# Optimization experiments

Measured on AMD Instinct MI355X. Metric: run time of the kernel, lower is better.

## Reference

```python
"""Two layers of a hybrid diffusion / flow-matching backbone over latent tokens with a context prefix.

Inputs:
  x      (BATCH, SEQ, D_MODEL)      noisy latent tokens on a grid (row = t // GRID_W, col = t % GRID_W)
  c      (BATCH, D_MODEL)           per-sample conditioning vector (timestep + pooled condition)
  ctx    (BATCH, CTX_LEN, D_MODEL)  un-noised context tokens (prefix of the same trunk)
  c_ctx  (D_MODEL,)                 learned constant modulation vector for context tokens
  per-layer weights stacked on a leading DEPTH axis.
Output: latent stream (BATCH, SEQ, D_MODEL).

Each layer: sandwich RMSNorm + adaLN modulation around ONE parallel mixer sub-layer whose single
combined input projection feeds four token mixers (short gated conv, multi-head latent attention,
2-D neighbourhood attention, Fourier mixing), each widened with a SiLU gate path, projected to
D_MODEL, merged by per-channel sigmoid gates and passed through one output projection.
"""
import jax, jax.numpy as jnp
from jax import lax
import numpy as np

D_MODEL = 2048
BATCH = 4
SEQ = 2048
DEPTH = 2

GRID_W = 64
CTX_LEN = 256
CONV_W = 1024
CONV_K = 3
MLA_HEADS = 8
MLA_NOPE = 128
MLA_ROPE = 64
MLA_V = 128
Q_LORA = 512
KV_LORA = 256
MLA_W = MLA_HEADS * MLA_V
MLA_SCALE = (MLA_NOPE + MLA_ROPE) ** -0.5
NA_HEADS = 16
NA_HD = 64
NA_W = NA_HEADS * NA_HD
NA_KH = 8
NA_KW = 16
NA_SCALE = NA_HD ** -0.5
FNET_GROUPS = 4
FNET_GW = 256
FNET_W = FNET_GROUPS * FNET_GW

N_BRANCH = 4
Q_BLOCK = 128
ROPE_THETA = 10000.0
EPS = 1e-6
IN_WIDTHS = (KV_LORA + MLA_ROPE, NA_W, NA_W, Q_LORA, NA_W, CONV_W, CONV_W, CONV_W, FNET_W,
             CONV_W, MLA_W, NA_W, FNET_W, N_BRANCH * D_MODEL)
KV_COLS = KV_LORA + MLA_ROPE + 2 * NA_W
N_IN = sum(IN_WIDTHS)


def _split(h, widths):
    offs = np.cumsum(widths)[:-1].tolist()
    return jnp.split(h, offs, axis=-1)


def _rmsnorm(x, g):
    xf = x.astype(jnp.float32)
    y = xf * lax.rsqrt(jnp.mean(xf * xf, axis=-1, keepdims=True) + EPS)
    return (y * g.astype(jnp.float32)).astype(x.dtype)


def _heads(t, h, d):
    return t.reshape(t.shape[0], t.shape[1], h, d)


def _axial_rope(x):
    n = x.shape[1]
    nf = MLA_ROPE // 4
    t = jnp.arange(n, dtype=jnp.int32)
    pos = jnp.stack([t // GRID_W, t % GRID_W], axis=-1).astype(jnp.float32)
    inv = ROPE_THETA ** (-jnp.arange(nf, dtype=jnp.float32) / nf)
    ang = pos[:, :, None] * inv
    cos = jnp.cos(ang)[None, :, None]
    sin = jnp.sin(ang)[None, :, None]
    xr = x.astype(jnp.float32).reshape(x.shape[:-1] + (2, 2, nf))
    a, b = xr[..., 0, :], xr[..., 1, :]
    out = jnp.stack([a * cos - b * sin, a * sin + b * cos], axis=-2)
    return out.reshape(x.shape).astype(x.dtype)


def _dense_attention(q, k, v, scale):
    b, s, h, d = q.shape
    nb = s // Q_BLOCK
    qb = q.reshape(b, nb, Q_BLOCK, h, d).swapaxes(0, 1)

    def one(qi):
        sc = jnp.einsum('bqhd,bkhd->bhqk', qi, k, preferred_element_type=jnp.float32) * scale
        p = jax.nn.softmax(sc, axis=-1).astype(v.dtype)
        return jnp.einsum('bhqk,bkhv->bqhv', p, v)

    out = lax.map(one, qb)
    return out.swapaxes(0, 1).reshape(b, s, h, v.shape[-1])


def _neighbourhood_attention(q, k, v, kc, vc, rpb):
    b, s, h, d = q.shape
    rows = s // GRID_W
    kh = min(NA_KH, rows)
    kw = NA_KW
    qg = q.reshape(b, rows, GRID_W, h, d).swapaxes(0, 1)
    kg = k.reshape(b, rows, GRID_W, h, d)
    vg = v.reshape(b, rows, GRID_W, h, d)
    row_start = jnp.clip(jnp.arange(rows, dtype=jnp.int32) - kh // 2, 0, rows - kh)
    cols = jnp.arange(GRID_W, dtype=jnp.int32)
    col_idx = jnp.clip(cols - kw // 2, 0, GRID_W - kw)[:, None] + jnp.arange(kw, dtype=jnp.int32)
    col_off = col_idx - cols[:, None] + (NA_KW - 1)

    def one(args):
        r, qr = args
        rs = row_start[r]
        kn = lax.dynamic_slice_in_dim(kg, rs, kh, axis=1)[:, :, col_idx]
        vn = lax.dynamic_slice_in_dim(vg, rs, kh, axis=1)[:, :, col_idx]
        row_off = rs + jnp.arange(kh, dtype=jnp.int32) - r + (NA_KH - 1)
        bias = rpb[:, row_off[None, :, None], col_off[:, None, :]].astype(jnp.float32)
        s_nb = jnp.einsum('bchd,bicjhd->bhcij', qr, kn, preferred_element_type=jnp.float32) * NA_SCALE + bias
        s_cx = jnp.einsum('bchd,bkhd->bhck', qr, kc, preferred_element_type=jnp.float32) * NA_SCALE
        logits = jnp.concatenate([s_nb.reshape(b, h, GRID_W, kh * kw), s_cx], axis=-1)
        p = jax.nn.softmax(logits, axis=-1).astype(v.dtype)
        p_nb = p[..., :kh * kw].reshape(b, h, GRID_W, kh, kw)
        p_cx = p[..., kh * kw:]
        return (jnp.einsum('bhcij,bicjhd->bchd', p_nb, vn)
                + jnp.einsum('bhck,bkhd->bchd', p_cx, vc))

    out = lax.map(one, (jnp.arange(rows, dtype=jnp.int32), qg))
    return out.swapaxes(0, 1).reshape(b, s, h * d)


def _short_conv(z, w):
    return lax.conv_general_dilated(z, w.astype(z.dtype)[:, None, :], (1,),
                                    [(CONV_K // 2, CONV_K // 2)],
                                    dimension_numbers=('NWC', 'WIO', 'NWC'),
                                    feature_group_count=z.shape[-1])


def _fourier(v):
    b, n, _ = v.shape
    f = jnp.fft.fft2(v.astype(jnp.float32).reshape(b, n, FNET_GROUPS, FNET_GW), axes=(1, 3), norm='ortho')
    return f.real.reshape(b, n, FNET_W).astype(v.dtype)


def _mla_kv(h, g_kv, w_ukv, rotate):
    b, n, _ = h.shape
    c_kv, k_r = _split(h, (KV_LORA, MLA_ROPE))
    kv = (_rmsnorm(c_kv, g_kv) @ w_ukv).reshape(b, n, MLA_HEADS, MLA_NOPE + MLA_V)
    k_nope, v = _split(kv, (MLA_NOPE, MLA_V))
    k_r = k_r[:, :, None, :]
    if rotate:
        k_r = _axial_rope(k_r)
    k = jnp.concatenate([k_nope, jnp.broadcast_to(k_r, (b, n, MLA_HEADS, MLA_ROPE))], axis=-1)
    return k, v


def _mla_q(h, g_q, w_uq, rotate):
    b, n, _ = h.shape
    q = (_rmsnorm(h, g_q) @ w_uq).reshape(b, n, MLA_HEADS, MLA_NOPE + MLA_ROPE)
    q_nope, q_r = _split(q, (MLA_NOPE, MLA_ROPE))
    if rotate:
        q_r = _axial_rope(q_r)
    return jnp.concatenate([q_nope, q_r], axis=-1)


def _combine(parts, mla_o, na_o, conv_w, w_p_conv, w_p_mla, w_p_na, w_p_fnet, w_out):
    cb, cc, cx, fv, g_cv, g_ml, g_na, g_fn, mg = parts[5:]
    conv_o = cb * _short_conv(cc * cx, conv_w)
    fn_o = _fourier(fv)
    b, n, _ = mg.shape
    gates = jax.nn.sigmoid(mg).reshape(b, n, N_BRANCH, D_MODEL)
    branches = ((conv_o, g_cv, w_p_conv), (mla_o, g_ml, w_p_mla), (na_o, g_na, w_p_na), (fn_o, g_fn, w_p_fnet))
    m = gates[:, :, 0] * ((conv_o * jax.nn.silu(g_cv)) @ w_p_conv)
    for i in range(1, N_BRANCH):
        o, g, w = branches[i]
        m = m + gates[:, :, i] * ((o * jax.nn.silu(g)) @ w)
    return m @ w_out


def _layer(xc, xl, c, c_ctx, g_pre, g_post, w_ada, b_ada, w_in, g_q, g_kv, w_uq, w_ukv,
           conv_w, na_rpb, w_p_conv, w_p_mla, w_p_na, w_p_fnet, w_out, ctx_out):
    shl, scl, gtl = jnp.split(jax.nn.silu(c) @ w_ada + b_ada, 3, axis=-1)
    shc, scc, gtc = jnp.split(jax.nn.silu(c_ctx) @ w_ada + b_ada, 3, axis=-1)
    ul = _rmsnorm(xl, g_pre) * (1 + scl[:, None]) + shl[:, None]
    uc = _rmsnorm(xc, g_pre) * (1 + scc) + shc
    b, s, _ = xl.shape

    pl = _split(ul @ w_in, IN_WIDTHS)
    if ctx_out:
        pc = _split(uc @ w_in, IN_WIDTHS)
    else:
        pc = _split(uc @ w_in[:, :KV_COLS], IN_WIDTHS[:3])

    kc_m, vc_m = _mla_kv(pc[0], g_kv, w_ukv, False)
    kc_n = _heads(pc[1], NA_HEADS, NA_HD)
    vc_n = _heads(pc[2], NA_HEADS, NA_HD)

    kl_m, vl_m = _mla_kv(pl[0], g_kv, w_ukv, True)
    ql_m = _mla_q(pl[3], g_q, w_uq, True)
    mla_l = _dense_attention(ql_m, jnp.concatenate([kc_m, kl_m], axis=1),
                             jnp.concatenate([vc_m, vl_m], axis=1), MLA_SCALE).reshape(b, s, MLA_W)
    na_l = _neighbourhood_attention(_heads(pl[4], NA_HEADS, NA_HD), _heads(pl[1], NA_HEADS, NA_HD),
                                    _heads(pl[2], NA_HEADS, NA_HD), kc_n, vc_n, na_rpb)
    yl = _combine(pl, mla_l, na_l, conv_w, w_p_conv, w_p_mla, w_p_na, w_p_fnet, w_out)
    xl_new = xl + gtl[:, None] * _rmsnorm(yl, g_post)

    if not ctx_out:
        return None, xl_new
    qc_m = _mla_q(pc[3], g_q, w_uq, False)
    mla_c = _dense_attention(qc_m, kc_m, vc_m, MLA_SCALE).reshape(xc.shape[0], xc.shape[1], MLA_W)
    na_c = _dense_attention(_heads(pc[4], NA_HEADS, NA_HD), kc_n, vc_n, NA_SCALE).reshape(xc.shape[0], xc.shape[1], NA_W)
    yc = _combine(pc, mla_c, na_c, conv_w, w_p_conv, w_p_mla, w_p_na, w_p_fnet, w_out)
    xc_new = xc + gtc * _rmsnorm(yc, g_post)
    return xc_new, xl_new


def setup_inputs(seed: int = 0) -> dict:
    key = jax.random.key(seed)
    ks = jax.random.split(key, 20)

    def nrm(k, shape, scale):
        return jax.random.normal(k, shape, jnp.float32) * scale

    return {
        'x': nrm(ks[0], (BATCH, SEQ, D_MODEL), 1.0),
        'c': nrm(ks[1], (BATCH, D_MODEL), 1.0),
        'ctx': nrm(ks[2], (BATCH, CTX_LEN, D_MODEL), 1.0),
        'c_ctx': nrm(ks[3], (D_MODEL,), 1.0),
        'g_pre': 1.0 + nrm(ks[4], (DEPTH, D_MODEL), 0.05),
        'g_post': 1.0 + nrm(ks[5], (DEPTH, D_MODEL), 0.05),
        'w_ada': nrm(ks[6], (DEPTH, D_MODEL, 3 * D_MODEL), 0.5 * D_MODEL ** -0.5),
        'b_ada': nrm(ks[7], (DEPTH, 3 * D_MODEL), 0.02),
        'w_in': nrm(ks[8], (DEPTH, D_MODEL, N_IN), D_MODEL ** -0.5),
        'g_q': 1.0 + nrm(ks[9], (DEPTH, Q_LORA), 0.05),
        'g_kv': 1.0 + nrm(ks[10], (DEPTH, KV_LORA), 0.05),
        'w_uq': nrm(ks[11], (DEPTH, Q_LORA, MLA_HEADS * (MLA_NOPE + MLA_ROPE)), Q_LORA ** -0.5),
        'w_ukv': nrm(ks[12], (DEPTH, KV_LORA, MLA_HEADS * (MLA_NOPE + MLA_V)), KV_LORA ** -0.5),
        'conv_w': nrm(ks[13], (DEPTH, CONV_K, CONV_W), CONV_K ** -0.5),
        'na_rpb': nrm(ks[14], (DEPTH, NA_HEADS, 2 * NA_KH - 1, 2 * NA_KW - 1), 0.1),
        'w_p_conv': nrm(ks[15], (DEPTH, CONV_W, D_MODEL), CONV_W ** -0.5),
        'w_p_mla': nrm(ks[16], (DEPTH, MLA_W, D_MODEL), MLA_W ** -0.5),
        'w_p_na': nrm(ks[17], (DEPTH, NA_W, D_MODEL), NA_W ** -0.5),
        'w_p_fnet': nrm(ks[18], (DEPTH, FNET_W, D_MODEL), FNET_W ** -0.5),
        'w_out': nrm(ks[19], (DEPTH, D_MODEL, D_MODEL), D_MODEL ** -0.5),
    }


def reference(x, c, ctx, c_ctx, g_pre, g_post, w_ada, b_ada, w_in, g_q, g_kv, w_uq, w_ukv,
              conv_w, na_rpb, w_p_conv, w_p_mla, w_p_na, w_p_fnet, w_out):
    xl, xc = x, ctx
    for i in range(DEPTH):
        xc, xl = _layer(xc, xl, c, c_ctx, g_pre[i], g_post[i], w_ada[i], b_ada[i], w_in[i],
                        g_q[i], g_kv[i], w_uq[i], w_ukv[i], conv_w[i], na_rpb[i],
                        w_p_conv[i], w_p_mla[i], w_p_na[i], w_p_fnet[i], w_out[i],
                        i < DEPTH - 1)
    return xl
```

## Files before the change

kernel.hip:

```cpp
#include <hip/hip_runtime.h>
#include <hip/hip_cooperative_groups.h>
#include <cstdio>
#include <cstdint>
namespace cg = cooperative_groups;
#ifndef PROBE_DUP
#define PROBE_DUP -1
#endif

#define GAS __attribute__((address_space(1)))
typedef unsigned short bf16_t;
typedef GAS bf16_t gbf;
typedef GAS float gf32;
typedef GAS unsigned char gu8;
typedef float f32x4 __attribute__((ext_vector_type(4)));
typedef unsigned u32x4 __attribute__((ext_vector_type(4)));
typedef unsigned u32x2 __attribute__((ext_vector_type(2)));

constexpr int DM = 2048, NB = 4, SEQ = 2048, CTXL = 256, DEPTH = 2;
constexpr int NLAT = NB * SEQ, NCTX = NB * CTXL, NROW = NLAT + NCTX;
constexpr int N_IN = 20288, NP = 20480;
constexpr int PP = 12288 + 64;
constexpr int KP2 = DM + 64;
constexpr int KP1 = 1024 + 64;
constexpr int KP4 = 4096 + 64;
constexpr int C_CKV = 0, C_KR = 256, C_NAK = 512, C_NAV = 1536, C_QL = 2560, C_NAQ = 3072, C_CB = 4096, C_CC = 5120, C_CX = 6144, C_FV = 7168,
              C_GCV = 8192, C_GML = 9216, C_GNA = 10240, C_GFN = 11264, C_MG = 12288;
constexpr int KVC_P = 2560;
constexpr int KMW = 1536, VMW = 1024, QMW = 1536, ABW = 4160;
constexpr float EPS = 1e-6f;
constexpr float LOG2E = 1.4426950408889634f;
constexpr float QSCALE = 0.07216878364870322f * LOG2E;
constexpr float NASCALE = 0.125f * LOG2E;
constexpr int NTHREADS = 512, NWAVES = 8;
constexpr int LDS_BYTES = 147456;

constexpr size_t al256(size_t x) { return (x + 255) / 256 * 256; }
constexpr size_t WS_WIN = 0;
constexpr size_t WS_WUKV = WS_WIN + al256((size_t)2 * NP * KP2 * 2);
constexpr size_t WS_WUQ = WS_WUKV + al256((size_t)2 * 2048 * 256 * 2);
constexpr size_t WS_WP = WS_WUQ + al256((size_t)2 * 1536 * 512 * 2);
constexpr size_t WS_WO = WS_WP + al256((size_t)2 * 4 * 2048 * KP1 * 2);
constexpr size_t WS_MOD = WS_WO + al256((size_t)2 * 2048 * KP2 * 2);
constexpr size_t WS_ROPE = WS_MOD + al256((size_t)2 * 5 * 6144 * 4);
constexpr size_t WS_DC = WS_ROPE + al256((size_t)64 * 16 * 2 * 4);
constexpr size_t WS_DN = WS_DC + al256((size_t)512 * 256 * 2);
constexpr size_t WS_DNC = WS_DN + al256((size_t)2048 * KP4 * 2);
constexpr size_t WS_U = WS_DNC + al256((size_t)256 * 512 * 2);
constexpr size_t WS_P = WS_U + al256((size_t)NROW * KP2 * 2);
constexpr size_t WS_KM = WS_P + al256((size_t)NROW * PP * 2);
constexpr size_t WS_VM = WS_KM + al256((size_t)NROW * KMW * 2);
constexpr size_t WS_QM = WS_VM + al256((size_t)NROW * VMW * 2);
constexpr size_t WS_AB = WS_QM + al256((size_t)NROW * QMW * 2);
constexpr size_t WS_GT = WS_AB + al256((size_t)NROW * ABW * 2);
constexpr size_t WS_GTC = WS_GT + al256((size_t)4 * 1024 * KP4 * 2);
constexpr size_t WS_MF = WS_GTC + al256((size_t)4 * 1024 * 512 * 2);
constexpr size_t WS_MB = WS_MF + al256((size_t)NROW * DM * 4);
constexpr size_t WS_Y = WS_MB + al256((size_t)NROW * KP2 * 2);
constexpr size_t WS_RKV = WS_Y + al256((size_t)NROW * DM * 4);
constexpr size_t WS_RQ = WS_RKV + al256((size_t)NROW * 4);
constexpr size_t WS_XL = WS_RQ + al256((size_t)NROW * 4);
constexpr size_t WS_NK = WS_XL + al256((size_t)NROW * DM * 4);
constexpr size_t WS_NV = WS_NK + al256((size_t)NROW * 1024 * 2);
constexpr size_t WS_NQ = WS_NV + al256((size_t)NROW * 1024 * 2);
constexpr size_t WS_MG = WS_NQ + al256((size_t)NROW * 1024 * 2);
constexpr size_t WS_SSQ = WS_MG + al256((size_t)4 * NROW * DM * 2);
constexpr size_t WS_BAR = WS_SSQ + al256((size_t)NCTX * 8 * 4);
constexpr size_t WS_END = WS_BAR + 16384;

struct Params { const gf32* in[20]; gf32* out; gu8* ws; };
enum { I_X = 0, I_C, I_CTX, I_CCTX, I_GPRE, I_GPOST, I_WADA, I_BADA, I_WIN, I_GQ, I_GKV, I_WUQ, I_WUKV, I_CONVW, I_RPB, I_WPC, I_WPM, I_WPN, I_WPF, I_WOUT };

__device__ __forceinline__ size_t hm_row(int r, int h, int NH) {
    return r < NLAT ? (size_t)(((r >> 11) * NH + h) * SEQ + (r & (SEQ - 1))) : (size_t)NB * NH * SEQ + (size_t)((((r - NLAT) >> 8) * NH + h) * CTXL + ((r - NLAT) & (CTXL - 1)));
}

__device__ __forceinline__ size_t mg_off(int z, int r, int c) { return ((((size_t)z * (NROW / 256) + (r >> 8)) * (DM / 256) + (c >> 8)) * 256 + (r & 255)) * 256 + (c & 255); }

__device__ __forceinline__ unsigned f2bf(float f) { unsigned u = __builtin_bit_cast(unsigned, f); return (u + 0x7fffu + ((u >> 16) & 1u)) >> 16; }
typedef float f32x2_t __attribute__((ext_vector_type(2))); typedef __bf16 bf16x2_t __attribute__((ext_vector_type(2)));
__device__ __forceinline__ unsigned pk2(float lo, float hi) { f32x2_t v = {lo, hi}; bf16x2_t b = __builtin_convertvector(v, bf16x2_t); return __builtin_bit_cast(unsigned, b); }
__device__ __forceinline__ float bf2f(unsigned short b) { return __builtin_bit_cast(float, (unsigned)b << 16); }
__device__ __forceinline__ float bflo(unsigned w) { return __builtin_bit_cast(float, w << 16); }
__device__ __forceinline__ float bfhi(unsigned w) { return __builtin_bit_cast(float, w & 0xffff0000u); }
__device__ __forceinline__ u32x2 pk4(f32x4 v) { u32x2 r; r.x = pk2(v[0], v[1]); r.y = pk2(v[2], v[3]); return r; }
__device__ __forceinline__ u32x4 pk8(f32x4 a, f32x4 b) { u32x4 r; r.x = pk2(a[0], a[1]); r.y = pk2(a[2], a[3]); r.z = pk2(b[0], b[1]); r.w = pk2(b[2], b[3]); return r; }
__device__ __forceinline__ void unpk8(u32x4 w, f32x4& a, f32x4& b) { a = (f32x4){bflo(w.x), bfhi(w.x), bflo(w.y), bfhi(w.y)}; b = (f32x4){bflo(w.z), bfhi(w.z), bflo(w.w), bfhi(w.w)}; }
__device__ __forceinline__ f32x4 unpk4(u32x2 w) { return (f32x4){bflo(w.x), bfhi(w.x), bflo(w.y), bfhi(w.y)}; }
__device__ __forceinline__ float sigmoidf_(float x) { return __builtin_amdgcn_rcpf(1.0f + __builtin_amdgcn_exp2f(x * -LOG2E)); }
__device__ __forceinline__ float siluf_(float x) { return x * __builtin_amdgcn_rcpf(1.0f + __builtin_amdgcn_exp2f(x * -LOG2E)); }
__device__ __forceinline__ float wave_sum(float v) {
#pragma unroll
    for (int o = 1; o < 64; o <<= 1) v += __shfl_xor(v, o);
    return v;
}
__device__ __forceinline__ float wave_max(float v) {
#pragma unroll
    for (int o = 1; o < 64; o <<= 1) v = fmaxf(v, __shfl_xor(v, o));
    return v;
}

typedef __attribute__((address_space(4))) const unsigned char* kargp_t;
__device__ __forceinline__ kargp_t karg_op() { kargp_t k = (kargp_t)__builtin_amdgcn_kernarg_segment_ptr(); asm volatile("" : "+s"(k)); return k; }
__device__ __forceinline__ const gf32* pin(int i) { return *(const gf32* const __attribute__((address_space(4)))*)(karg_op() + 8 * i); }
__device__ __forceinline__ gf32* pout() { return *(gf32* const __attribute__((address_space(4)))*)(karg_op() + 8 * 20); }
__device__ __forceinline__ gu8* wsb() { return *(gu8* const __attribute__((address_space(4)))*)(karg_op() + 8 * 21); }
__device__ __forceinline__ int tid_op() { int t = threadIdx.x; asm volatile("" : "+v"(t)); return t; }

struct GemmJob { const gbf* A; int lda; const gbf* Bt; int ldb; int M, N, K; };

#define LAS __attribute__((address_space(3)))
typedef short bf16x8 __attribute__((ext_vector_type(8)));
namespace fg {
constexpr int BM = 256, BK = 64, HALF = 128, HTB = HALF * BK * 2, STAGE_BYTES = 8 * HTB, NXCD = 8, WGM = 4;
__device__ __forceinline__ int lds_byte(int r, int c) { const int st = (r >> 4) * 2 + (c >> 5), rr = r & 15, cc = c & 31, ob = rr * 64 + cc * 2; return st * 1024 + (ob ^ (((ob >> 9) & 1) << 5)); }
__device__ __forceinline__ void stage_rc(int b, int& R, int& C) { const int st = b / 1024, sb = b % 1024, swz = sb ^ (((sb >> 9) & 1) << 5); R = (st >> 1) * 16 + swz / 64; C = (st & 1) * 32 + (swz % 64) / 2; }
__device__ __forceinline__ int perm32(int rho) { const int n = rho >> 4, i = rho & 15; return 8 * (i >> 2) + 4 * n + (i & 3); }
struct Unit { const GAS char* A; const GAS char* B; int pm, pn, z; };
template <class Map> struct Sched {
    Map map; int nM, nN, nz, G, c;
    __device__ __forceinline__ bool next(int i, Unit& u) const {
        const int per = nM * nN, nwg = per * nz; const long L = (long)i * G + c; if (L >= nwg) return false;
        int wgid = (int)L; { const int q = nwg / NXCD, r = nwg % NXCD, xcd = wgid % NXCD, off = wgid / NXCD; wgid = (xcd < r ? xcd * (q + 1) : r * (q + 1) + (xcd - r) * q) + off; }
        const int z = wgid / per, w = wgid % per;
        const int nig = WGM * nN, gidx = w / nig, fm = gidx * WGM, gsz = (nM - fm) < WGM ? (nM - fm) : WGM;
        u.pm = fm + ((w % nig) % gsz); u.pn = (w % nig) / gsz; u.z = z; u.A = (const GAS char*)map.a(z, u.pm); u.B = (const GAS char*)map.b(z, u.pn); return true;
    }
};
template <class Epi, class S_>
__device__ __forceinline__ void gemm(LAS unsigned char* lds, int lda, int ldb, int K, const S_& S, const Epi& E) {
    const int tid = tid_op(), wid = __builtin_amdgcn_readfirstlane(tid >> 6), lane = tid & 63, wr = wid >> 2, wc = wid & 3, fr = lane & 15, fq = lane >> 4;
    int Kop = K; asm volatile("" : "+s"(Kop));
    const int nt = Kop / BK;
    unsigned voffA[2], voffB[2];
#pragma unroll
    for (int i = 0; i < 2; ++i) { int R, C; stage_rc(tid * 16 + i * 8192, R, C); const int Rb = Epi::PERM ? ((R & ~31) + perm32(R & 31)) : R;
        voffA[i] = (unsigned)(R * lda + C) * 2u; voffB[i] = (unsigned)(Rb * ldb + C) * 2u; }
    const size_t kstep = (size_t)(BK * 2);
    const size_t hstepA = (size_t)HALF * lda * 2, hstepB = (size_t)HALF * ldb * 2;
    const unsigned ldsw = (unsigned)wid * 1024u;
    const int aoff = lds_byte(wr * 64 + fr, fq * 8), boff = lds_byte(wc * 32 + fr, fq * 8);
#define FG_SA(b, h) (((b) * 2 + (h)) * HTB)
#define FG_SB(b, h) ((4 + (b) * 2 + (h)) * HTB)
#define FG_STAGE(bufoff, gbase, voff) do { _Pragma("unroll") for (int _i = 0; _i < 2; ++_i) \
        __builtin_amdgcn_global_load_lds((const GAS unsigned*)((const GAS char*)(gbase) + (voff)[_i]), (LAS unsigned*)(lds + (bufoff) + ldsw + _i * 8192), 16, 0, 0); } while (0)
#define FG_LDA(dst, b, h) do { _Pragma("unroll") for (int m = 0; m < 4; ++m) _Pragma("unroll") for (int k = 0; k < 2; ++k) dst[m][k] = *(const LAS bf16x8*)(lds + FG_SA(b, h) + aoff + m * 2048 + k * 1024); } while (0)
#define FG_LDB(dst, b, h) do { _Pragma("unroll") for (int n = 0; n < 2; ++n) _Pragma("unroll") for (int k = 0; k < 2; ++k) dst[n][k] = *(const LAS bf16x8*)(lds + FG_SB(b, h) + boff + n * 2048 + k * 1024); } while (0)
#define FG_MMA(ai, bj, At, Bt) do { __builtin_amdgcn_s_setprio(1); _Pragma("unroll") for (int m = 0; m < 4; ++m) _Pragma("unroll") for (int n = 0; n < 2; ++n) _Pragma("unroll") for (int k = 0; k < 2; ++k) \
        acc[ai][bj][m][n] = __builtin_amdgcn_mfma_f32_16x16x32_bf16(Bt[n][k], At[m][k], acc[ai][bj][m][n], 0, 0, 0); __builtin_amdgcn_s_setprio(0); } while (0)
#define FG_WAIT_V(n) asm volatile("s_waitcnt vmcnt(" #n ")" ::: "memory")
#define FG_WAIT_L(n) asm volatile("s_waitcnt lgkmcnt(" #n ")" ::: "memory")
#define FG_BAR __builtin_amdgcn_s_barrier()
#define FG_SCHED __builtin_amdgcn_sched_barrier(0)
    Unit cur, nxt; int ui = 0;
    if (!S.next(0, cur)) return;
    f32x4 acc[2][2][4][2];
#pragma unroll
    for (int a = 0; a < 2; ++a)
#pragma unroll
        for (int b = 0; b < 2; ++b)
#pragma unroll
            for (int m = 0; m < 4; ++m)
#pragma unroll
                for (int n = 0; n < 2; ++n) acc[a][b][m][n] = (f32x4){0.f, 0.f, 0.f, 0.f};
    bf16x8 At[4][2], B0[2][2], B1[2][2];
    const GAS char* cA = cur.A; const GAS char* cB = cur.B;
    FG_STAGE(FG_SB(0, 0), cB, voffB); FG_STAGE(FG_SB(0, 1), cB + hstepB, voffB); FG_STAGE(FG_SA(0, 0), cA, voffA); FG_STAGE(FG_SA(0, 1), cA + hstepA, voffA);
    if (wr == 1) FG_BAR;
    FG_WAIT_V(2); FG_BAR;
    FG_STAGE(FG_SB(1, 0), cB + kstep, voffB); FG_STAGE(FG_SA(1, 0), cA + kstep, voffA); FG_STAGE(FG_SB(1, 1), cB + hstepB + kstep, voffB);
    FG_WAIT_V(6); FG_BAR;
    for (;;) {
        const bool has_next = S.next(ui + 1, nxt);
        const GAS char* nA = has_next ? nxt.A : cA; const GAS char* nB = has_next ? nxt.B : cB;
        for (int t = 0; t < nt; t += 2) {
            const bool last = (t == nt - 2);
            const GAS char* a1 = cA + (size_t)(t + 1) * kstep;
            const GAS char* a2 = last ? nA : cA + (size_t)(t + 2) * kstep; const GAS char* b2 = last ? nB : cB + (size_t)(t + 2) * kstep;
            const GAS char* a3 = a2 + kstep; const GAS char* b3 = b2 + kstep;
            FG_LDB(B0, 0, 0); FG_LDB(B1, 0, 1); FG_SCHED; FG_LDA(At, 0, 0); FG_STAGE(FG_SA(1, 1), a1 + hstepA, voffA);
            FG_WAIT_V(8); FG_WAIT_L(0); FG_BAR; FG_MMA(0, 0, At, B0); FG_MMA(0, 1, At, B1); FG_BAR; FG_SCHED;
            FG_LDA(At, 0, 1); FG_STAGE(FG_SB(0, 0), b2, voffB); FG_STAGE(FG_SB(0, 1), b2 + hstepB, voffB); FG_STAGE(FG_SA(0, 0), a2, voffA);
            FG_WAIT_V(8); FG_WAIT_L(0); FG_BAR; FG_MMA(1, 0, At, B0); FG_MMA(1, 1, At, B1); FG_BAR; FG_SCHED;
            FG_LDB(B0, 1, 0); FG_LDB(B1, 1, 1); FG_SCHED; FG_LDA(At, 1, 0); FG_STAGE(FG_SA(0, 1), a2 + hstepA, voffA);
            FG_WAIT_V(8); FG_WAIT_L(0); FG_BAR; FG_MMA(0, 0, At, B0); FG_MMA(0, 1, At, B1); FG_BAR; FG_SCHED;
            FG_LDA(At, 1, 1); FG_STAGE(FG_SB(1, 0), b3, voffB); FG_STAGE(FG_SB(1, 1), b3 + hstepB, voffB); FG_STAGE(FG_SA(1, 0), a3, voffA);
            FG_WAIT_V(8); FG_WAIT_L(0); FG_BAR; FG_MMA(1, 0, At, B0); FG_MMA(1, 1, At, B1); FG_BAR; FG_SCHED;
        }
        if (wr == 0) FG_BAR;
        bool keep_acc = false;
        {
            const auto Ez = E.z(cur.z);
            if constexpr (Epi::CHAIN) keep_acc = Epi::keep(cur.z);
            if constexpr (Epi::CHAIN) Ez.pre(cur.pm, cur.pn, cur.z);
#pragma unroll
            for (int ai = 0; ai < 2; ++ai)
#pragma unroll
                for (int m = 0; m < 4; ++m)
#pragma unroll
                    for (int bj = 0; bj < 2; ++bj) {
                        const int row_ = cur.pm * BM + ai * HALF + wr * 64 + m * 16 + fr, col_ = cur.pn * BM + bj * HALF + wc * 32 + (Epi::PERM ? 8 : 4) * fq;
                        if constexpr (Epi::CHAIN) Ez.chain(row_, col_, acc[ai][bj][m][0], acc[ai][bj][m][1], cur.z);
                        else Ez(row_, col_, acc[ai][bj][m][0], acc[ai][bj][m][1]);
                        if (bj == 1 && (m & 1)) asm volatile("" ::: "memory");
                    }
            if constexpr (Epi::CHAIN) Ez.post(cur.pm, cur.pn, cur.z);
        }
        if (!has_next) break;
        if (!keep_acc) {
#pragma unroll
        for (int a = 0; a < 2; ++a)
#pragma unroll
            for (int b = 0; b < 2; ++b)
#pragma unroll
                for (int m = 0; m < 4; ++m)
#pragma unroll
                    for (int n = 0; n < 2; ++n) acc[a][b][m][n] = (f32x4){0.f, 0.f, 0.f, 0.f};
        }
        cur = nxt; cA = nA; cB = nB; ++ui;
        if (wr == 1) FG_BAR;
    }
    FG_WAIT_V(0);
    FG_BAR;
#undef FG_SA
#undef FG_SB
#undef FG_STAGE
#undef FG_LDA
#undef FG_LDB
#undef FG_MMA
#undef FG_WAIT_V
#undef FG_WAIT_L
#undef FG_BAR
#undef FG_SCHED
}

struct UnitM { const GAS char* A; const GAS char* B; int lda, ldb, nt, pm, pn, z, job; };
template <class EpiM, class SM>
__device__ __forceinline__ void gemm_multi(LAS unsigned char* lds, const SM& S, const EpiM& E) {
    const int tid = tid_op(), wid = __builtin_amdgcn_readfirstlane(tid >> 6), lane = tid & 63, wr = wid >> 2, wc = wid & 3, fr = lane & 15, fq = lane >> 4;
    int sR[2], sRb[2], sC[2];
#pragma unroll
    for (int i = 0; i < 2; ++i) { stage_rc(tid * 16 + i * 8192, sR[i], sC[i]); sRb[i] = (sR[i] & ~31) + perm32(sR[i] & 31); }
    const size_t kstep = (size_t)(BK * 2);
    const unsigned ldsw = (unsigned)wid * 1024u;
    const int aoff = lds_byte(wr * 64 + fr, fq * 8), boff = lds_byte(wc * 32 + fr, fq * 8);
#define FG_SA(b, h) (((b) * 2 + (h)) * HTB)
#define FG_SB(b, h) ((4 + (b) * 2 + (h)) * HTB)
#define FG_STAGE(bufoff, gbase, voff) do { _Pragma("unroll") for (int _i = 0; _i < 2; ++_i) \
        __builtin_amdgcn_global_load_lds((const GAS unsigned*)((const GAS char*)(gbase) + (voff)[_i]), (LAS unsigned*)(lds + (bufoff) + ldsw + _i * 8192), 16, 0, 0); } while (0)
#define FG_LDA(dst, b, h) do { _Pragma("unroll") for (int m = 0; m < 4; ++m) _Pragma("unroll") for (int k = 0; k < 2; ++k) dst[m][k] = *(const LAS bf16x8*)(lds + FG_SA(b, h) + aoff + m * 2048 + k * 1024); } while (0)
#define FG_LDB(dst, b, h) do { _Pragma("unroll") for (int n = 0; n < 2; ++n) _Pragma("unroll") for (int k = 0; k < 2; ++k) dst[n][k] = *(const LAS bf16x8*)(lds + FG_SB(b, h) + boff + n * 2048 + k * 1024); } while (0)
#define FG_MMA(ai, bj, At, Bt) do { __builtin_amdgcn_s_setprio(1); _Pragma("unroll") for (int m = 0; m < 4; ++m) _Pragma("unroll") for (int n = 0; n < 2; ++n) _Pragma("unroll") for (int k = 0; k < 2; ++k) \
        acc[ai][bj][m][n] = __builtin_amdgcn_mfma_f32_16x16x32_bf16(Bt[n][k], At[m][k], acc[ai][bj][m][n], 0, 0, 0); __builtin_amdgcn_s_setprio(0); } while (0)
#define FG_WAIT_V(n) asm volatile("s_waitcnt vmcnt(" #n ")" ::: "memory")
#define FG_WAIT_L(n) asm volatile("s_waitcnt lgkmcnt(" #n ")" ::: "memory")
#define FG_BAR __builtin_amdgcn_s_barrier()
#define FG_SCHED __builtin_amdgcn_sched_barrier(0)
#define FG_OFFS(u, vA, vB, hA, hB) do { _Pragma("unroll") for (int _i = 0; _i < 2; ++_i) { vA[_i] = (unsigned)(sR[_i] * (u).lda + sC[_i]) * 2u; vB[_i] = (unsigned)(sRb[_i] * (u).ldb + sC[_i]) * 2u; } \
        hA = (size_t)HALF * (u).lda * 2; hB = (size_t)HALF * (u).ldb * 2; } while (0)
    UnitM cur, nxt; int ui = 0;
    if (!S.next(0, cur)) return;
    unsigned vAc[2], vBc[2], vAn[2], vBn[2]; size_t hAc, hBc, hAn, hBn;
    FG_OFFS(cur, vAc, vBc, hAc, hBc);
    f32x4 acc[2][2][4][2];
#pragma unroll
    for (int a = 0; a < 2; ++a)
#pragma unroll
        for (int b = 0; b < 2; ++b)
#pragma unroll
            for (int m = 0; m < 4; ++m)
#pragma unroll
                for (int n = 0; n < 2; ++n) acc[a][b][m][n] = (f32x4){0.f, 0.f, 0.f, 0.f};
    bf16x8 At[4][2], B0[2][2], B1[2][2];
    const GAS char* cA = cur.A; const GAS char* cB = cur.B;
    FG_STAGE(FG_SB(0, 0), cB, vBc); FG_STAGE(FG_SB(0, 1), cB + hBc, vBc); FG_STAGE(FG_SA(0, 0), cA, vAc); FG_STAGE(FG_SA(0, 1), cA + hAc, vAc);
    if (wr == 1) FG_BAR;
    FG_WAIT_V(2); FG_BAR;
    FG_STAGE(FG_SB(1, 0), cB + kstep, vBc); FG_STAGE(FG_SA(1, 0), cA + kstep, vAc); FG_STAGE(FG_SB(1, 1), cB + hBc + kstep, vBc);
    FG_WAIT_V(6); FG_BAR;
    for (;;) {
        const bool has_next = S.next(ui + 1, nxt);
        if (!has_next) nxt = cur;
        FG_OFFS(nxt, vAn, vBn, hAn, hBn);
        const GAS char* nA = nxt.A; const GAS char* nB = nxt.B;
        const int nt = cur.nt;
        for (int t = 0; t < nt; t += 2) {
            const bool last = (t == nt - 2);
            const GAS char* a1 = cA + (size_t)(t + 1) * kstep;
            const GAS char* a2 = last ? nA : cA + (size_t)(t + 2) * kstep; const GAS char* b2 = last ? nB : cB + (size_t)(t + 2) * kstep;
            const GAS char* a3 = a2 + kstep; const GAS char* b3 = b2 + kstep;
            unsigned vA2[2], vB2[2];
#pragma unroll
            for (int _i = 0; _i < 2; ++_i) { vA2[_i] = last ? vAn[_i] : vAc[_i]; vB2[_i] = last ? vBn[_i] : vBc[_i]; }
            const size_t hA2 = last ? hAn : hAc, hB2 = last ? hBn : hBc;
            FG_LDB(B0, 0, 0); FG_LDB(B1, 0, 1); FG_SCHED; FG_LDA(At, 0, 0); FG_STAGE(FG_SA(1, 1), a1 + hAc, vAc);
            FG_WAIT_V(8); FG_WAIT_L(0); FG_BAR; FG_MMA(0, 0, At, B0); FG_MMA(0, 1, At, B1); FG_BAR; FG_SCHED;
            FG_LDA(At, 0, 1); FG_STAGE(FG_SB(0, 0), b2, vB2); FG_STAGE(FG_SB(0, 1), b2 + hB2, vB2); FG_STAGE(FG_SA(0, 0), a2, vA2);
            FG_WAIT_V(8); FG_WAIT_L(0); FG_BAR; FG_MMA(1, 0, At, B0); FG_MMA(1, 1, At, B1); FG_BAR; FG_SCHED;
            FG_LDB(B0, 1, 0); FG_LDB(B1, 1, 1); FG_SCHED; FG_LDA(At, 1, 0); FG_STAGE(FG_SA(0, 1), a2 + hA2, vA2);
            FG_WAIT_V(8); FG_WAIT_L(0); FG_BAR; FG_MMA(0, 0, At, B0); FG_MMA(0, 1, At, B1); FG_BAR; FG_SCHED;
            FG_LDA(At, 1, 1); FG_STAGE(FG_SB(1, 0), b3, vB2); FG_STAGE(FG_SB(1, 1), b3 + hB2, vB2); FG_STAGE(FG_SA(1, 0), a3, vA2);
            FG_WAIT_V(8); FG_WAIT_L(0); FG_BAR; FG_MMA(1, 0, At, B0); FG_MMA(1, 1, At, B1); FG_BAR; FG_SCHED;
        }
        if (wr == 0) FG_BAR;
#pragma unroll
        for (int ai = 0; ai < 2; ++ai)
#pragma unroll
            for (int m = 0; m < 4; ++m)
#pragma unroll
                for (int bj = 0; bj < 2; ++bj) {
                    E.apply(cur, cur.pm * BM + ai * HALF + wr * 64 + m * 16 + fr, cur.pn * BM + bj * HALF + wc * 32 + 8 * fq, acc[ai][bj][m][0], acc[ai][bj][m][1]);
                    if (bj == 1 && (m & 1)) asm volatile("" ::: "memory");
                }
        if (!has_next) break;
#pragma unroll
        for (int a = 0; a < 2; ++a)
#pragma unroll
            for (int b = 0; b < 2; ++b)
#pragma unroll
                for (int m = 0; m < 4; ++m)
#pragma unroll
                    for (int n = 0; n < 2; ++n) acc[a][b][m][n] = (f32x4){0.f, 0.f, 0.f, 0.f};
        cur = nxt; cA = nA; cB = nB; ++ui;
#pragma unroll
        for (int _i = 0; _i < 2; ++_i) { vAc[_i] = vAn[_i]; vBc[_i] = vBn[_i]; }
        hAc = hAn; hBc = hBn;
        if (wr == 1) FG_BAR;
    }
    FG_WAIT_V(0);
    FG_BAR;
#undef FG_SA
#undef FG_SB
#undef FG_STAGE
#undef FG_LDA
#undef FG_LDB
#undef FG_MMA
#undef FG_WAIT_V
#undef FG_WAIT_L
#undef FG_BAR
#undef FG_SCHED
#undef FG_OFFS
}
struct SchedBranch { const gbf* AB; const gbf* WpT; int nM, nN, G, c, pm0;
    __device__ __forceinline__ bool next(int i, Unit& u) const {
        const int nwg = nM * nN; const long L = (long)(i >> 2) * G + c; if (L >= nwg) return false;
        int wgid = (int)L; { const int q = nwg / NXCD, r = nwg % NXCD, xcd = wgid % NXCD, off = wgid / NXCD; wgid = (xcd < r ? xcd * (q + 1) : r * (q + 1) + (xcd - r) * q) + off; }
        const int nig = WGM * nN, gidx = wgid / nig, fm = gidx * WGM, gsz = (nM - fm) < WGM ? (nM - fm) : WGM;
        u.pm = fm + ((wgid % nig) % gsz); u.pn = (wgid % nig) / gsz; u.z = i & 3;
        u.A = (const GAS char*)(AB + (size_t)(pm0 + u.pm) * BM * ABW + u.z * 1024); u.B = (const GAS char*)(WpT + ((size_t)u.z * 2048 + (size_t)u.pn * BM) * KP1); return true;
    }
};
struct SchedBranchH { const gbf* AB; const gbf* WpT; int nM, nN, c, pm0;
    __device__ __forceinline__ bool next(int i, Unit& u) const {
        if (i >= 2 || (c >> 1) >= nM * nN) return false;
        const int t = c >> 1; u.pm = t % nM; u.pn = t / nM; u.z = 2 * (c & 1) + i;
        u.A = (const GAS char*)(AB + (size_t)(pm0 + u.pm) * BM * ABW + u.z * 1024); u.B = (const GAS char*)(WpT + ((size_t)u.z * 2048 + (size_t)u.pn * BM) * KP1); return true;
    }
};
struct SchedIn0 { const gbf* U; const gbf* WinT; int G, c, i0, i1;
    __device__ __forceinline__ bool next(int i, Unit& u) const {
        const int ii = i + i0; if (ii >= i1) return false;
        const int L = ii * G + c; if (L >= 36 * 80) return false;
        const int xcd = L & 7, off = L >> 3; int t, nNc, pn0;
        if (off < 216) { t = xcd * 216 + off; nNc = 48; pn0 = 0; } else { t = xcd * 144 + (off - 216); nNc = 32; pn0 = 48; }
        const int nig = WGM * nNc, gidx = t / nig, fm = gidx * WGM, gsz = (36 - fm) < WGM ? (36 - fm) : WGM;
        u.pm = fm + ((t % nig) % gsz); u.pn = pn0 + (t % nig) / gsz; u.z = 0;
        u.A = (const GAS char*)(U + (size_t)u.pm * BM * KP2); u.B = (const GAS char*)(WinT + (size_t)u.pn * BM * KP2); return true;
    }
};
struct MapPlain { const gbf* A; int lda; const gbf* Bt; int ldb;
    __device__ __forceinline__ const gbf* a(int, int pm) const { return A + (size_t)pm * BM * lda; }
    __device__ __forceinline__ const gbf* b(int, int pn) const { return Bt + (size_t)pn * BM * ldb; } };
}

template <class Epi>
__device__ __forceinline__ void gemm_fast_plain(unsigned char* lds, const GemmJob j, const Epi& E, int gid, int G) {
    __syncthreads();
    fg::Sched<fg::MapPlain> S{fg::MapPlain{j.A, j.lda, j.Bt, j.ldb}, j.M / 256, j.N / 256, 1, G, gid};
    fg::gemm((LAS unsigned char*)lds, j.lda, j.ldb, j.K, S, E);
    __syncthreads();
}

struct MapF1 { const gbf* DC; const gbf* Pfv; int zrows;
    __device__ __forceinline__ const gbf* a(int, int pm) const { return DC + (size_t)pm * 256 * 256; }
    __device__ __forceinline__ const gbf* b(int z, int pn) const { return Pfv + ((size_t)(z >> 2) * zrows + (size_t)pn * 256) * PP + (z & 3) * 256; } };
struct MapF2 { const gbf* DN; const gbf* GT; int ld;
    __device__ __forceinline__ const gbf* a(int, int pm) const { return DN + (size_t)pm * 256 * ld; }
    __device__ __forceinline__ const gbf* b(int z, int pn) const { return GT + ((size_t)z * 1024 + (size_t)pn * 256) * ld; } };
template <class Map, class Epi>
__device__ __forceinline__ void gemm_fast_z(unsigned char* lds, const Map& map, int lda, int ldb, int K, int nM, int nN, int nz, const Epi& E, int c, int Gs) {
    __syncthreads();
    if (c >= 0) { fg::Sched<Map> S{map, nM, nN, nz, Gs, c}; fg::gemm((LAS unsigned char*)lds, lda, ldb, K, S, E); }
    __syncthreads();
}

template <class Epi>
__device__ __forceinline__ void gemm_run(unsigned char* lds, const GemmJob j, const Epi& E, int first, int stride) {
    gemm_fast_plain(lds, j, E, first, stride);
}

struct EpiInProj {
    static constexpr bool PERM = true, CHAIN = false;
    gbf* P; int row0; gbf* NK; gbf* NV; gbf* NQ; gbf* MG;
    __device__ __forceinline__ EpiInProj z(int) const { return *this; }
    __device__ __forceinline__ void operator()(int row, int col, f32x4 a, f32x4 b) const {
        if (col >= C_MG) {
#pragma unroll
            for (int i = 0; i < 4; ++i) { a[i] = sigmoidf_(fminf(fmaxf(a[i], -30.f), 30.f)); b[i] = sigmoidf_(fminf(fmaxf(b[i], -30.f), 30.f)); }
        } else if (col >= C_GCV) {
#pragma unroll
            for (int i = 0; i < 4; ++i) { a[i] = siluf_(a[i]); b[i] = siluf_(b[i]); }
        } else if (col >= C_NAQ && col < C_CB) { a = a * NASCALE; b = b * NASCALE; }
        const int r = row0 + row;
        if (col >= C_MG) { const int cc = col - C_MG; __builtin_nontemporal_store(pk8(a, b), (GAS u32x4*)(MG + mg_off(cc >> 11, r, cc & 2047))); }
        else if (col >= C_NAK && col < C_CB && !(col >= C_QL && col < C_NAQ)) {
            const int sel = (col < C_NAV) ? 0 : (col < C_QL) ? 1 : 2, cc = (col < C_NAV) ? col - C_NAK : (col < C_QL) ? col - C_NAV : col - C_NAQ;
            __builtin_nontemporal_store(pk8(a, b), (GAS u32x4*)(NK + (size_t)sel * ((WS_NV - WS_NK) / 2) + hm_row(r, cc >> 6, 16) * 64 + (cc & 63)));
        } else __builtin_nontemporal_store(pk8(a, b), (GAS u32x4*)(P + (size_t)r * PP + col));
    }
};
struct EpiInProjC1 {
    static constexpr bool PERM = true, CHAIN = false;
    gbf* P; gbf* NK; gbf* KM; gf32* SSQ;
    __device__ __forceinline__ EpiInProjC1 z(int) const { return *this; }
    __device__ __forceinline__ void operator()(int row, int col, f32x4 a, f32x4 b) const {
        const int r = NLAT + row;
        if (col < 256) {
            *(GAS u32x4*)(P + (size_t)r * PP + col) = pk8(a, b);
            float s = a[0] * a[0] + a[1] * a[1] + a[2] * a[2] + a[3] * a[3] + b[0] * b[0] + b[1] * b[1] + b[2] * b[2] + b[3] * b[3];
            s += __shfl_xor(s, 16); s += __shfl_xor(s, 32);
            if ((col & 31) == 0) SSQ[(size_t)row * 8 + (col >> 5)] = s;
        } else if (col < 512) {
            if (col < 320) { const u32x4 v = pk8(a, b);
#pragma unroll
                for (int h = 0; h < 8; ++h) *(GAS u32x4*)(KM + hm_row(r, h, 8) * 192 + 128 + (col - 256)) = v; }
        } else {
            const int sel = (col < C_NAV) ? 0 : 1, cc = (col < C_NAV) ? col - C_NAK : col - C_NAV;
            *(GAS u32x4*)(NK + (size_t)sel * ((WS_NV - WS_NK) / 2) + hm_row(r, cc >> 6, 16) * 64 + (cc & 63)) = pk8(a, b);
        }
    }
};
struct EpiKvUp {
    static constexpr bool PERM = true, CHAIN = false;
    gbf* KM; gbf* VM; const gf32* rstd; int row0;
    __device__ __forceinline__ EpiKvUp z(int) const { return *this; }
    __device__ __forceinline__ void operator()(int row, int col, f32x4 a, f32x4 b) const {
        const int r = row0 + row, h = col >> 8, jj = col & 255; const float s = rstd[r];
        const size_t hr = hm_row(r, h, 8); gbf* p = (jj < 128) ? KM + hr * 192 + jj : VM + hr * 128 + (jj - 128);
        *(GAS u32x4*)p = pk8(a * s, b * s);
    }
};
struct EpiQUp {
    static constexpr bool PERM = false, CHAIN = false;
    gbf* QM; const gf32* rstd; const gf32* rope; int row0;
    __device__ __forceinline__ EpiQUp z(int) const { return *this; }
    __device__ __forceinline__ void operator()(int row, int col, f32x4 a, f32x4 b) const {
        const int r = row0 + row, h = col / 192, jj = col - h * 192; const float s = rstd[r] * QSCALE;
        a = a * s; b = b * s;
        if (jj >= 128 && r < NLAT) {
            const int t = r & (SEQ - 1), e = jj - 128, pos = (e < 32) ? (t >> 6) : (t & 63), f0 = e & 15;
            const gf32* rp = rope + (pos * 16 + f0) * 2;
#pragma unroll
            for (int i = 0; i < 4; ++i) { const float c = rp[2 * i], sn = rp[2 * i + 1]; const float x = a[i], y = b[i]; a[i] = x * c - y * sn; b[i] = x * sn + y * c; }
        }
        gbf* p = QM + hm_row(r, h, 8) * 192 + jj;
        *(GAS u32x2*)p = pk4(a); *(GAS u32x2*)(p + 16) = pk4(b);
    }
};
struct EpiF1 {
    static constexpr bool PERM = true, CHAIN = false;
    gbf* GT; int S; int g;
    __device__ __forceinline__ EpiF1 z(int zz) const { return EpiF1{GT + (size_t)(zz >> 2) * 1024 * 2 * S, S, zz & 3}; }
    __device__ __forceinline__ void operator()(int row, int col, f32x4 a, f32x4 b) const {
        *(GAS u32x4*)(GT + (size_t)(g * 256 + (row & 255)) * (2 * S) + (row >> 8) * S + col) = pk8(a, b);
    }
};
struct EpiF2 {
    static constexpr bool PERM = true, CHAIN = false;
    gbf* AB; const gbf* P; int row0; int zrows;
    __device__ __forceinline__ EpiF2 z(int zz) const { return EpiF2{AB, P, row0 + zz * zrows, zrows}; }
    __device__ __forceinline__ void operator()(int row, int col, f32x4 a, f32x4 b) const {
        const size_t r = (size_t)(row0 + row);
        f32x4 ga, gb; unpk8(*(const GAS u32x4*)(P + r * PP + C_GFN + col), ga, gb);
        *(GAS u32x4*)(AB + r * ABW + 3072 + col) = pk8(a * ga, b * gb);
    }
};
struct EpiF2M {
    static constexpr bool PERM = true, CHAIN = false;
    gbf* AB; const gbf* P; int row0; int zrows;
    __device__ __forceinline__ EpiF2M z(int zz) const { return EpiF2M{AB, P, row0 + zz * zrows, zrows}; }
    __device__ __forceinline__ void operator()(int row, int col, f32x4 a, f32x4 b) const {
        const size_t r = (size_t)(row0 + row);
        f32x4 ga, gb; unpk8(*(const GAS u32x4*)(P + r * PP + C_GFN + col), ga, gb);
        *(GAS u32x4*)(AB + r * ABW + 3072 + col) = pk8(a * ga, b * gb);
        if (row != 0) {
            const size_t rm = (size_t)(row0 + SEQ - row); const int gbase = col & ~255, c = col & 255;
            const int cA = gbase + 248 - c, cB = gbase + ((256 - c) & 255);
            f32x4 xa, xb, ya, yb; unpk8(*(const GAS u32x4*)(P + rm * PP + C_GFN + cA), xa, xb); unpk8(*(const GAS u32x4*)(P + rm * PP + C_GFN + cB), ya, yb);
            gbf* o = AB + rm * ABW + 3072;
            *(GAS unsigned short*)(o + cA + 1) = (unsigned short)f2bf(b[3] * xa[1]);
            *(GAS unsigned*)(o + cA + 2) = pk2(b[2] * xa[2], b[1] * xa[3]);
            *(GAS unsigned*)(o + cA + 4) = pk2(b[0] * xb[0], a[3] * xb[1]);
            *(GAS unsigned*)(o + cA + 6) = pk2(a[2] * xb[2], a[1] * xb[3]);
            *(GAS unsigned short*)(o + cB) = (unsigned short)f2bf(a[0] * ya[0]);
            (void)yb;
        }
    }
};
struct EpiBranch {
    static constexpr bool PERM = true, CHAIN = false;
    gf32* MF; gbf* MB; const gbf* P; int i; int row0;
    __device__ __forceinline__ EpiBranch z(int) const { return *this; }
    __device__ __forceinline__ void operator()(int row, int col, f32x4 a, f32x4 b) const {
        const size_t r = (size_t)(row0 + row);
        f32x4 ga, gb; unpk8(*(const GAS u32x4*)(P + r * PP + C_MG + i * DM + col), ga, gb);
        gf32* m = MF + r * DM + col;
        f32x4 va = a * ga, vb = b * gb;
        if (i > 0) { va += *(const GAS f32x4*)m; vb += *(const GAS f32x4*)(m + 4); }
        if (i < 3) { *(GAS f32x4*)m = va; *(GAS f32x4*)(m + 4) = vb; }
        else *(GAS u32x4*)(MB + r * DM + col) = pk8(va, vb);
    }
};
struct EpiChain {
    static constexpr bool PERM = true, CHAIN = true;
    gbf* MB; const gbf* P; int row0;
    __device__ __forceinline__ EpiChain z(int) const { return *this; }
    static __device__ __forceinline__ bool keep(int zz) { return zz < 3; }
    __device__ __forceinline__ void pre(int, int, int) const {}
    __device__ __forceinline__ void post(int, int, int) const {}
    __device__ __forceinline__ void chain(int row, int col, f32x4& a, f32x4& b, int zz) const {
        const size_t r = (size_t)(row0 + row);
        if (zz < 3) {
            f32x4 ga, gb, ha, hb; unpk8(__builtin_nontemporal_load((const GAS u32x4*)(P + mg_off(zz, (int)r, col))), ga, gb); unpk8(__builtin_nontemporal_load((const GAS u32x4*)(P + mg_off(zz + 1, (int)r, col))), ha, hb);
#pragma unroll
            for (int i = 0; i < 4; ++i) { a[i] *= ga[i] * __builtin_amdgcn_rcpf(ha[i]); b[i] *= gb[i] * __builtin_amdgcn_rcpf(hb[i]); }
        } else {
            f32x4 ga, gb; unpk8(__builtin_nontemporal_load((const GAS u32x4*)(P + mg_off(3, (int)r, col))), ga, gb);
            *(GAS u32x4*)(MB + r * KP2 + col) = pk8(a * ga, b * gb);
        }
    }
};
#define HC_FLAG0 3700
struct EpiChainH {
    static constexpr bool PERM = true, CHAIN = true;
    gbf* MB; const gbf* P; int row0; gf32* PART; unsigned* flags;
    __device__ __forceinline__ EpiChainH z(int) const { return *this; }
    static __device__ __forceinline__ bool keep(int zz) { return (zz & 1) == 0; }
    __device__ __forceinline__ void pre(int pm, int pn, int zz) const {
        if (zz == 3) {
            if (threadIdx.x == 0) { unsigned sp = 0; while (__hip_atomic_load(flags + pm * 8 + pn, __ATOMIC_ACQUIRE, __HIP_MEMORY_SCOPE_AGENT) == 0u && ++sp < (1u << 22)) __builtin_amdgcn_s_sleep(2); }
            __syncthreads(); __builtin_amdgcn_fence(__ATOMIC_ACQUIRE, "agent");
        }
    }
    __device__ __forceinline__ void post(int pm, int pn, int zz) const {
        if (zz == 1) {
            asm volatile("s_waitcnt vmcnt(0)" ::: "memory"); __syncthreads();
            if (threadIdx.x == 0) { __builtin_amdgcn_fence(__ATOMIC_RELEASE, "agent"); __hip_atomic_store(flags + pm * 8 + pn, 1u, __ATOMIC_RELEASE, __HIP_MEMORY_SCOPE_AGENT); }
        }
    }
    __device__ __forceinline__ void chain(int row, int col, f32x4& a, f32x4& b, int zz) const {
        const size_t r = (size_t)(row0 + row);
        if ((zz & 1) == 0) {
            f32x4 ga, gb, ha, hb; unpk8(__builtin_nontemporal_load((const GAS u32x4*)(P + mg_off(zz, (int)r, col))), ga, gb); unpk8(__builtin_nontemporal_load((const GAS u32x4*)(P + mg_off(zz + 1, (int)r, col))), ha, hb);
#pragma unroll
            for (int i = 0; i < 4; ++i) { a[i] *= ga[i] * __builtin_amdgcn_rcpf(ha[i]); b[i] *= gb[i] * __builtin_amdgcn_rcpf(hb[i]); }
        } else {
            f32x4 ga, gb; unpk8(__builtin_nontemporal_load((const GAS u32x4*)(P + mg_off(zz, (int)r, col))), ga, gb);
            gf32* pp = PART + (size_t)row * DM + col;
            if (zz == 1) { *(GAS f32x4*)pp = a * ga; *(GAS f32x4*)(pp + 4) = b * gb; }
            else { const f32x4 pa = *(const GAS f32x4*)pp, pb = *(const GAS f32x4*)(pp + 4); *(GAS u32x4*)(MB + r * KP2 + col) = pk8(a * ga + pa, b * gb + pb); }
        }
    }
};
struct EpiOut {
    static constexpr bool PERM = true, CHAIN = false;
    gf32* Y; int row0;
    __device__ __forceinline__ EpiOut z(int) const { return *this; }
    __device__ __forceinline__ void operator()(int row, int col, f32x4 a, f32x4 b) const {
        gf32* p = Y + (size_t)(row0 + row) * DM + col; *(GAS f32x4*)p = a; *(GAS f32x4*)(p + 4) = b;
    }
};

struct EpiC2 {
    gbf* KM; gbf* VM; gbf* QM; gbf* GT; gbf* GTC; const gf32* RKV; const gf32* RQ; const gf32* rope; const gf32* SSQ;
    __device__ __forceinline__ void apply(const fg::UnitM& u, int row, int col, f32x4 a, f32x4 b) const {
        if (u.job == 0) {
            const int h = col >> 8, jj = col & 255; float s;
            if (SSQ != nullptr && row >= NLAT) { const f32x4 s0 = *(const GAS f32x4*)(SSQ + (size_t)(row - NLAT) * 8), s1 = *(const GAS f32x4*)(SSQ + (size_t)(row - NLAT) * 8 + 4);
                s = rsqrtf(((s0[0] + s0[1]) + (s0[2] + s0[3]) + (s1[0] + s1[1]) + (s1[2] + s1[3])) * (1.0f / 256.0f) + EPS); }
            else s = RKV[row];
            const size_t hr = hm_row(row, h, 8); gbf* p = (jj < 128) ? KM + hr * 192 + jj : VM + hr * 128 + (jj - 128);
            *(GAS u32x4*)p = pk8(a * s, b * s);
        } else if (u.job == 1) {
            const int h = col / 192, jj = col - h * 192; const float s = RQ[row] * QSCALE;
            a = a * s; b = b * s;
            if (jj >= 128 && row < NLAT) {
                const int t = row & (SEQ - 1), e = jj - 128, pos = (e < 32) ? (t >> 6) : (t & 63), f0 = e & 15; const bool second = (e & 16) != 0;
                const gf32* rp = rope + (pos * 16 + f0) * 2;
                const f32x4 cs0 = *(const GAS f32x4*)rp, cs1 = *(const GAS f32x4*)(rp + 4), cs2 = *(const GAS f32x4*)(rp + 8), cs3 = *(const GAS f32x4*)(rp + 12);
                const float cc[8] = {cs0[0], cs0[2], cs1[0], cs1[2], cs2[0], cs2[2], cs3[0], cs3[2]}, ss[8] = {cs0[1], cs0[3], cs1[1], cs1[3], cs2[1], cs2[3], cs3[1], cs3[3]};
#pragma unroll
                for (int i = 0; i < 4; ++i) { const float ya = __shfl_xor(a[i], 32), yb = __shfl_xor(b[i], 32);
                    a[i] = second ? (ya * ss[i] + a[i] * cc[i]) : (a[i] * cc[i] - ya * ss[i]);
                    b[i] = second ? (yb * ss[4 + i] + b[i] * cc[4 + i]) : (b[i] * cc[4 + i] - yb * ss[4 + i]); }
            }
            *(GAS u32x4*)(QM + hm_row(row, h, 8) * 192 + jj) = pk8(a, b);
        } else {
            const int S_ = (u.job == 2) ? SEQ : CTXL, ld_ = (u.job == 2) ? KP4 : 2 * CTXL; gbf* G_ = (u.job == 2) ? GT : GTC; const int bb = u.z >> 2, g = u.z & 3;
            *(GAS u32x4*)(G_ + (size_t)bb * 1024 * ld_ + (size_t)(g * 256 + (row & 255)) * ld_ + (row >> 8) * S_ + col) = pk8(a, b);
        }
    }
};
struct SchedC2 {
    const gbf* P; const gbf* WukvT; const gbf* WuqT; const gbf* DC; int nq_tiles, n3, G, c;
    __device__ __forceinline__ bool next(int i, fg::UnitM& u) const {
        int L = i * G + c; const int n0 = (NROW / 256) * 8, n1 = nq_tiles * 6, n2 = 16 * 2 * 8;
        if (L < n0) { u.job = 0; u.pm = L >> 3; u.pn = L & 7; u.z = 0; u.lda = PP; u.ldb = 256; u.nt = 4;
            u.A = (const GAS char*)(P + (size_t)u.pm * 256 * PP + C_CKV); u.B = (const GAS char*)(WukvT + (size_t)u.pn * 256 * 256); return true; }
        L -= n0;
        if (L < n1) { u.job = 1; u.pm = L / 6; u.pn = L % 6; u.z = 0; u.lda = PP; u.ldb = 512; u.nt = 8;
            u.A = (const GAS char*)(P + (size_t)u.pm * 256 * PP + C_QL); u.B = (const GAS char*)(WuqT + (size_t)u.pn * 256 * 512); return true; }
        L -= n1;
        if (L < n2) { u.job = 2; u.z = L >> 4; u.pm = (L >> 3) & 1; u.pn = L & 7; u.lda = 256; u.ldb = PP; u.nt = 4;
            u.A = (const GAS char*)(DC + (size_t)u.pm * 256 * 256); u.B = (const GAS char*)(P + ((size_t)(u.z >> 2) * SEQ + (size_t)u.pn * 256) * PP + C_FV + (u.z & 3) * 256); return true; }
        L -= n2;
        if (L < n3) { u.job = 3; u.z = L >> 1; u.pm = L & 1; u.pn = 0; u.lda = 256; u.ldb = PP; u.nt = 4;
            u.A = (const GAS char*)(DC + (size_t)u.pm * 256 * 256); u.B = (const GAS char*)(P + ((size_t)NLAT + (size_t)(u.z >> 2) * CTXL) * PP + C_FV + (u.z & 3) * 256); return true; }
        return false;
    }
};

struct TrItem { const gf32* W; gbf* WT; const gf32* ks; int N, ldt, k0, n0, nd0; };
constexpr int TR_IN = 32 * 634, TR_KV = 4 * 64, TR_Q = 8 * 48, TR_P = 16 * 64, TR_O = 32 * 64;
constexpr int TR_PER_L = TR_IN + TR_KV + TR_Q + 4 * TR_P + TR_O;
__device__ __forceinline__ TrItem tr_decode(int it) {
    gu8* ws = wsb();
    const int l = it / TR_PER_L; int r = it % TR_PER_L;
    const gf32* W; gbf* WT; const gf32* ks = nullptr; int K, N, ldt; bool remap = false;
    if (r < TR_IN) { W = pin(I_WIN) + (size_t)l * DM * N_IN; K = DM; N = N_IN; WT = (gbf*)(ws + WS_WIN) + (size_t)l * NP * KP2; ldt = KP2; remap = true; }
    else if ((r -= TR_IN) < TR_KV) { W = pin(I_WUKV) + (size_t)l * 256 * 2048; K = 256; N = 2048; WT = (gbf*)(ws + WS_WUKV) + (size_t)l * 2048 * 256; ldt = 256; ks = pin(I_GKV) + l * 256; }
    else if ((r -= TR_KV) < TR_Q) { W = pin(I_WUQ) + (size_t)l * 512 * 1536; K = 512; N = 1536; WT = (gbf*)(ws + WS_WUQ) + (size_t)l * 1536 * 512; ldt = 512; ks = pin(I_GQ) + l * 512; }
    else if ((r -= TR_Q) < 4 * TR_P) { const int b = r / TR_P; r = r % TR_P; W = pin(I_WPC + b) + (size_t)l * 1024 * 2048; K = 1024; N = 2048; WT = (gbf*)(ws + WS_WP) + ((size_t)l * 4 + b) * 2048 * KP1; ldt = KP1; }
    else { r -= 4 * TR_P; W = pin(I_WOUT) + (size_t)l * 2048 * 2048; K = 2048; N = 2048; WT = (gbf*)(ws + WS_WO) + (size_t)l * 2048 * KP2; ldt = KP2; }
    (void)K;
    const int nblk = N / 32, kb = r / nblk, nb = r % nblk, n0 = 32 * nb;
    return TrItem{W, WT, ks, N, ldt, 64 * kb, n0, (remap && n0 >= 320) ? n0 + 192 : n0};
}
__device__ __forceinline__ void tr_load(const TrItem& t, float (&v)[32], int lane) {
    const gf32* src = t.W + (size_t)(t.k0 + (lane >> 5)) * t.N + t.n0 + (lane & 31);
#pragma unroll
    for (int i = 0; i < 32; ++i) v[i] = __builtin_nontemporal_load(src + (size_t)(2 * i) * t.N);
}
__device__ __forceinline__ void tr_to_lds(const TrItem& t, const float (&v)[32], int lane, float* scr) {
    if (t.ks != nullptr) {
#pragma unroll
        for (int i = 0; i < 32; ++i) { const int kk = 2 * i + (lane >> 5); scr[kk * 33 + (lane & 31)] = v[i] * t.ks[t.k0 + kk]; }
    } else {
#pragma unroll
        for (int i = 0; i < 32; ++i) { const int kk = 2 * i + (lane >> 5); scr[kk * 33 + (lane & 31)] = v[i]; }
    }
    __builtin_amdgcn_fence(__ATOMIC_RELEASE, "wavefront"); asm volatile("s_waitcnt lgkmcnt(0)" ::: "memory");
}
__device__ __forceinline__ void tr_store(const TrItem& t, int lane, const float* scr) {
    const int c = lane & 7;
#pragma unroll
    for (int j = 0; j < 4; ++j) { const int n = (lane >> 3) + 8 * j; const float* s = scr + (8 * c) * 33 + n;
        u32x4 o; o.x = pk2(s[0 * 33], s[1 * 33]); o.y = pk2(s[2 * 33], s[3 * 33]); o.z = pk2(s[4 * 33], s[5 * 33]); o.w = pk2(s[6 * 33], s[7 * 33]);
        __builtin_nontemporal_store(o, (GAS u32x4*)(t.WT + (size_t)(t.nd0 + n) * t.ldt + t.k0 + 8 * c)); }
    asm volatile("s_waitcnt lgkmcnt(0)" ::: "memory");
}
__device__ __forceinline__ void weight_transposes(unsigned char* lds, int beg, int end, int gw, int ngw) {
    const int tid = tid_op(), lane = tid & 63, wid = tid >> 6;
    float* scr = (float*)lds + wid * (64 * 33);
    int it = beg + gw;
    if (it >= end) return;
    float v[32];
    TrItem cur = tr_decode(it);
    tr_load(cur, v, lane);
    while (true) {
        tr_to_lds(cur, v, lane, scr);
        const int nit = it + ngw; const bool more = nit < end;
        TrItem nx = cur;
        if (more) { nx = tr_decode(nit); tr_load(nx, v, lane); }
        tr_store(cur, lane, scr);
        if (!more) break;
        cur = nx; it = nit;
    }
}

__device__ __forceinline__ void phase0(const Params& p, unsigned char* lds, int gid, int G) {
    const int tid = tid_op(), lane = tid & 63, wid = tid >> 6;
    gu8* ws = wsb();
    {
        float* sv = (float*)lds;
        float* part = sv + 5 * 2048;
        bool have = false;
        for (int it = gid; it < 2 * 96; it += G) {
            if (!have) {
                for (int i = tid; i < 5 * 2048; i += NTHREADS) { const float v = (i < 4 * 2048) ? pin(I_C)[i] : pin(I_CCTX)[i - 4 * 2048]; sv[i] = siluf_(v); }
                have = true;
            }
            __syncthreads();
            const int l = it / 96, nb = it % 96;
            const gf32* W = pin(I_WADA) + (size_t)l * DM * 6144 + nb * 64 + lane;
            float a0 = 0.f, a1 = 0.f, a2 = 0.f, a3 = 0.f, a4 = 0.f;
#pragma unroll 8
            for (int k = wid * 256; k < wid * 256 + 256; ++k) {
                const float w = W[(size_t)k * 6144];
                a0 = fmaf(sv[k], w, a0); a1 = fmaf(sv[2048 + k], w, a1); a2 = fmaf(sv[4096 + k], w, a2); a3 = fmaf(sv[6144 + k], w, a3); a4 = fmaf(sv[8192 + k], w, a4);
            }
            part[(wid * 5 + 0) * 64 + lane] = a0; part[(wid * 5 + 1) * 64 + lane] = a1; part[(wid * 5 + 2) * 64 + lane] = a2; part[(wid * 5 + 3) * 64 + lane] = a3; part[(wid * 5 + 4) * 64 + lane] = a4;
            __syncthreads();
            if (tid < 320) {
                const int r = tid / 64, cidx = tid % 64; float s = 0.f;
#pragma unroll
                for (int w = 0; w < 8; ++w) s += part[(w * 5 + r) * 64 + cidx];
                const int n = nb * 64 + cidx;
                ((gf32*)(ws + WS_MOD))[((size_t)l * 5 + r) * 6144 + n] = s + pin(I_BADA)[(size_t)l * 6144 + n];
            }
        }
        __syncthreads();
    }
    {
        const long gt = (long)gid * NTHREADS + tid, NT = (long)G * NTHREADS;
        gf32* rope = (gf32*)(ws + WS_ROPE);
        for (long i = gt; i < 64 * 16; i += NT) { const int pos = (int)(i >> 4), f = (int)(i & 15); const float inv = exp2f(-(float)f * (13.287712379549449f / 16.0f)); const float ang = (float)pos * inv;
            rope[2 * i] = cosf(ang); rope[2 * i + 1] = sinf(ang); }
        gbf* DC = (gbf*)(ws + WS_DC);
        for (long i = gt; i < 512 * 256; i += NT) { const int m = (int)(i >> 8), k = (int)(i & 255); const int jdx = ((m & 255) * k) & 255; const float ang = (float)jdx * (6.283185307179586f / 256.0f);
            DC[i] = (bf16_t)f2bf((m < 256 ? cosf(ang) : sinf(ang)) * 0.0625f); }
        gbf* DN = (gbf*)(ws + WS_DN);
        for (long i = gt; i < (long)2048 * 4096; i += NT) { const int n = (int)(i >> 12), k = (int)(i & 4095); const int jdx = (n * (k & 2047)) & 2047; const float ang = (float)jdx * (6.283185307179586f / 2048.0f);
            DN[(size_t)n * KP4 + k] = (bf16_t)f2bf((k < 2048 ? cosf(ang) : -sinf(ang)) * 0.02209708691207961f); }
        gbf* DNC = (gbf*)(ws + WS_DNC);
        for (long i = gt; i < 256 * 512; i += NT) { const int n = (int)(i >> 9), k = (int)(i & 511); const int jdx = (n * (k & 255)) & 255; const float ang = (float)jdx * (6.283185307179586f / 256.0f);
            DNC[i] = (bf16_t)f2bf((k < 256 ? cosf(ang) : -sinf(ang)) * 0.0625f); }
        for (long i = gt; i < (long)2 * 192 * DM / 8; i += NT) { const int l = (int)(i / (192 * DM / 8)); const long r = i % (192 * DM / 8);
            *(GAS u32x4*)((gbf*)(ws + WS_WIN) + (size_t)l * NP * KP2 + (size_t)(320 + r / (DM / 8)) * KP2 + (r % (DM / 8)) * 8) = (u32x4){0u, 0u, 0u, 0u}; }
    }
    weight_transposes(lds, 0, (G == 256) ? TR_PER_L : 2 * TR_PER_L, gid * NWAVES + wid, G * NWAVES);
}

__device__ __forceinline__ void u_row(const f32x4 (&v)[8], float rstd, const gf32* gpre, const gf32* mod  , gbf* urow, int lane) {
#pragma unroll
    for (int j = 0; j < 8; ++j) { const int c = 4 * lane + 256 * j;
        const f32x4 g = *(const GAS f32x4*)(gpre + c), sh = *(const GAS f32x4*)(mod + c), sc = *(const GAS f32x4*)(mod + 2048 + c);
        const f32x4 o = v[j] * rstd * g * (sc + 1.0f) + sh;
        *(GAS u32x2*)(urow + c) = pk4(o); }
}
__device__ __forceinline__ void phase_uprep0(const Params& p, int gid, int G) {
    const int tid = tid_op(), lane = tid & 63, gw = gid * NWAVES + (tid >> 6), NGW = G * NWAVES;
    const gf32* mod0 = (const gf32*)(wsb() + WS_MOD);
    gbf* U = (gbf*)(wsb() + WS_U);
    for (int r = gw; r < NROW; r += NGW) {
        const gf32* xr = (r < NLAT) ? pin(I_X) + (size_t)r * DM : pin(I_CTX) + (size_t)(r - NLAT) * DM;
        const int mr = (r < NLAT) ? (r >> 11) : 4;
        f32x4 v[8]; float s = 0.f;
#pragma unroll
        for (int j = 0; j < 8; ++j) { v[j] = *(const GAS f32x4*)(xr + 4 * lane + 256 * j); s += v[j][0] * v[j][0] + v[j][1] * v[j][1] + v[j][2] * v[j][2] + v[j][3] * v[j][3]; }
        const float rstd = rsqrtf(wave_sum(s) * (1.0f / DM) + EPS);
        u_row(v, rstd, pin(I_GPRE), mod0 + (size_t)mr * 6144, U + (size_t)r * KP2, lane);
    }
}
__device__ __forceinline__ void phase_final(const Params& p, int l, int rbeg, int rend, int cu, int ncu) {
    const int tid = tid_op(), lane = tid & 63, gw = rbeg + cu * NWAVES + (tid >> 6), NGW = ncu * NWAVES;
    const gf32* mod = (const gf32*)(wsb() + WS_MOD) + (size_t)l * 5 * 6144;
    const gf32* Y = (const gf32*)(wsb() + WS_Y);
    gf32* XL = (gf32*)(wsb() + WS_XL);
    gbf* U = (gbf*)(wsb() + WS_U);
    const int nrows = rend;
    auto xrow = [&](int r) -> const gf32* { return (l == 0) ? ((r < NLAT) ? pin(I_X) + (size_t)r * DM : pin(I_CTX) + (size_t)(r - NLAT) * DM) : XL + (size_t)r * DM; };
    f32x4 y[8], x[8], yn[8], xn[8];
    if (gw < nrows) { const gf32* yr = Y + (size_t)gw * DM; const gf32* xr = xrow(gw);
#pragma unroll
        for (int j = 0; j < 8; ++j) { y[j] = *(const GAS f32x4*)(yr + 4 * lane + 256 * j); x[j] = *(const GAS f32x4*)(xr + 4 * lane + 256 * j); } }
    for (int r = gw; r < nrows; r += NGW) {
        const int rn = r + NGW;
        if (rn < nrows) { const gf32* yr = Y + (size_t)rn * DM; const gf32* xr = xrow(rn);
#pragma unroll
            for (int j = 0; j < 8; ++j) { yn[j] = *(const GAS f32x4*)(yr + 4 * lane + 256 * j); xn[j] = *(const GAS f32x4*)(xr + 4 * lane + 256 * j); } }
        const int mr = (r < NLAT) ? (r >> 11) : 4;
        gf32* orow = (l == 0) ? XL + (size_t)r * DM : pout() + (size_t)r * DM;
        float s = 0.f;
#pragma unroll
        for (int j = 0; j < 8; ++j) s += y[j][0] * y[j][0] + y[j][1] * y[j][1] + y[j][2] * y[j][2] + y[j][3] * y[j][3];
        const float rstd = rsqrtf(wave_sum(s) * (1.0f / DM) + EPS);
        float s2 = 0.f;
#pragma unroll
        for (int j = 0; j < 8; ++j) { const int c = 4 * lane + 256 * j;
            const f32x4 g = *(const GAS f32x4*)(pin(I_GPOST) + (size_t)l * DM + c), gt = *(const GAS f32x4*)(mod + (size_t)mr * 6144 + 4096 + c);
            const f32x4 o = x[j] + gt * (y[j] * rstd * g);
            *(GAS f32x4*)(orow + c) = o; y[j] = o; s2 += o[0] * o[0] + o[1] * o[1] + o[2] * o[2] + o[3] * o[3]; }
        if (l == 0) {
            const float rstd2 = rsqrtf(wave_sum(s2) * (1.0f / DM) + EPS);
            u_row(y, rstd2, pin(I_GPRE) + DM, mod + 5 * 6144 + (size_t)mr * 6144, U + (size_t)r * KP2, lane);
        }
#pragma unroll
        for (int j = 0; j < 8; ++j) { y[j] = yn[j]; x[j] = xn[j]; }
    }
}
__device__ __forceinline__ void c1_loadz(const gbf* pr, bool ok, int lane, f32x4 (&z)[4]) {
#pragma unroll
    for (int j = 0; j < 4; ++j) { const int c = 4 * lane + 256 * j;
        if (ok) z[j] = unpk4(*(const GAS u32x2*)(pr + C_CC + c)) * unpk4(*(const GAS u32x2*)(pr + C_CX + c)); else z[j] = (f32x4){0.f, 0.f, 0.f, 0.f}; }
}
__device__ __forceinline__ void phase_c1(const Params& p, int l, int nrows, int gid, int G) {
    const int tid = tid_op(), lane = tid & 63, gw = gid * NWAVES + (tid >> 6), NGW = G * NWAVES;
    const gbf* P = (const gbf*)(wsb() + WS_P);
    gbf* KM = (gbf*)(wsb() + WS_KM); gbf* AB = (gbf*)(wsb() + WS_AB);
    gf32* RKV = (gf32*)(wsb() + WS_RKV); gf32* RQ = (gf32*)(wsb() + WS_RQ);
    const gf32* rope = (const gf32*)(wsb() + WS_ROPE);
    const gf32* cw = pin(I_CONVW) + (size_t)l * 3 * 1024;
    const int chunk = (nrows + NGW - 1) / NGW, rbeg = gw * chunk, rend = min(rbeg + chunk, nrows);
    if (rbeg >= rend) return;
    f32x4 w0[4], w1[4], w2[4];
#pragma unroll
    for (int j = 0; j < 4; ++j) { const int c = 4 * lane + 256 * j; w0[j] = *(const GAS f32x4*)(cw + c); w1[j] = *(const GAS f32x4*)(cw + 1024 + c); w2[j] = *(const GAS f32x4*)(cw + 2048 + c); }
    auto seqpos = [](int r, int& t, int& slen) { if (r < NLAT) { t = r & (SEQ - 1); slen = SEQ; } else { t = (r - NLAT) & (CTXL - 1); slen = CTXL; } };
    f32x4 zp[4], zc[4], zn[4];
    { int t, slen; seqpos(rbeg, t, slen); const bool full0 = (rbeg < NLAT) || (l == 0);
      c1_loadz(P + (size_t)(rbeg - 1) * PP, full0 && t > 0, lane, zp); c1_loadz(P + (size_t)rbeg * PP, full0, lane, zc); (void)slen; }
    for (int r = rbeg; r < rend; ++r) {
        const gbf* pr = P + (size_t)r * PP;
        const bool full = (r < NLAT) || (l == 0);
        int t, slen; seqpos(r, t, slen);
        c1_loadz(pr + PP, (r + 1 < NROW) && ((r + 1 < NLAT) || (l == 0)), lane, zn);
        const float mp = (t > 0) ? 1.f : 0.f, mn = (t < slen - 1) ? 1.f : 0.f;
        const u32x2 ckv = *(const GAS u32x2*)(pr + C_CKV + 4 * lane);
        u32x2 q0 = {0u, 0u}, q1 = {0u, 0u}, cb[4], gc[4];
        if (full) { q0 = *(const GAS u32x2*)(pr + C_QL + 4 * lane); q1 = *(const GAS u32x2*)(pr + C_QL + 256 + 4 * lane);
#pragma unroll
            for (int j = 0; j < 4; ++j) { const int c = 4 * lane + 256 * j; cb[j] = *(const GAS u32x2*)(pr + C_CB + c); gc[j] = *(const GAS u32x2*)(pr + C_GCV + c); } }
        float x = bf2f(pr[C_KR + lane]);
        float rc = 1.f, rsn = 0.f;
        if (r < NLAT) { const int tt = r & (SEQ - 1), pos = (lane < 32) ? (tt >> 6) : (tt & 63), f = lane & 15; rc = rope[(pos * 16 + f) * 2]; rsn = rope[(pos * 16 + f) * 2 + 1]; }
        { const f32x4 v = unpk4(ckv); const float s = wave_sum(v[0] * v[0] + v[1] * v[1] + v[2] * v[2] + v[3] * v[3]);
          if (lane == 0) RKV[r] = rsqrtf(s * (1.0f / 256.0f) + EPS); }
        if (full) { const f32x4 v0 = unpk4(q0), v1 = unpk4(q1);
          const float s = wave_sum(v0[0] * v0[0] + v0[1] * v0[1] + v0[2] * v0[2] + v0[3] * v0[3] + v1[0] * v1[0] + v1[1] * v1[1] + v1[2] * v1[2] + v1[3] * v1[3]);
          if (lane == 0) RQ[r] = rsqrtf(s * (1.0f / 512.0f) + EPS); }
        {
          const float y = __shfl_xor(x, 16);
          x = (lane & 16) ? (y * rsn + x * rc) : (x * rc - y * rsn);
          const bf16_t o = (bf16_t)f2bf(x);
#pragma unroll
          for (int h = 0; h < 8; ++h) KM[hm_row(r, h, 8) * 192 + 128 + lane] = o; }
        if (full) {
#pragma unroll
          for (int j = 0; j < 4; ++j) { const int c = 4 * lane + 256 * j;
              const f32x4 o = (zp[j] * (w0[j] * mp) + zc[j] * w1[j] + zn[j] * (w2[j] * mn)) * unpk4(cb[j]) * unpk4(gc[j]);
              *(GAS u32x2*)(AB + (size_t)r * ABW + c) = pk4(o); } }
#pragma unroll
        for (int j = 0; j < 4; ++j) { zp[j] = zc[j]; zc[j] = zn[j]; }
    }
}

namespace fa {
typedef float f32x16 __attribute__((ext_vector_type(16)));
typedef short s16x4 __attribute__((ext_vector_type(4)));
constexpr float THRL = 8.0f;
__device__ __forceinline__ int crow(int r, int hi) { return (r & 3) + 8 * (r >> 2) + 4 * hi; }
__device__ __forceinline__ unsigned cvtpk(float lo, float hi) { unsigned r; asm volatile("v_cvt_pk_bf16_f32 %0, %1, %2" : "=v"(r) : "v"(lo), "v"(hi)); return r; }
template <int OFF> __device__ __forceinline__ s16x4 tr_read(int vb) { s16x4 r; asm volatile("ds_read_b64_tr_b16 %0, %1 offset:%2" : "=&v"(r) : "v"(vb), "i"(OFF) : "memory"); return r; }
__device__ __forceinline__ int v_rd_base(int lane) { return ((lane & 3) << 3) | (((lane >> 2) & 3) << 6) | (((lane >> 4) & 1) << 5) | (((lane >> 5) & 1) << 8); }
template <int NCB, int D0> __device__ __forceinline__ void pv_one(f32x16& od, int vb, bf16x8 pa0, bf16x8 pa1, bf16x8 pa2, bf16x8 pa3) {
    constexpr int KS = 2 * NCB * 512, HF = NCB * 512, B = D0 * 512;
    const s16x4 l0 = tr_read<B + 0 * KS>(vb), h0 = tr_read<B + 0 * KS + HF>(vb), l1 = tr_read<B + 1 * KS>(vb), h1 = tr_read<B + 1 * KS + HF>(vb);
    const s16x4 l2 = tr_read<B + 2 * KS>(vb), h2 = tr_read<B + 2 * KS + HF>(vb), l3 = tr_read<B + 3 * KS>(vb), h3 = tr_read<B + 3 * KS + HF>(vb);
    asm volatile("s_waitcnt lgkmcnt(0)" ::: "memory"); __builtin_amdgcn_sched_barrier(0);
#define FA_PK(L, H) (bf16x8){L[0], L[1], L[2], L[3], H[0], H[1], H[2], H[3]}
    od = __builtin_amdgcn_mfma_f32_32x32x16_bf16(pa0, FA_PK(l0, h0), od, 0, 0, 0);
    od = __builtin_amdgcn_mfma_f32_32x32x16_bf16(pa1, FA_PK(l1, h1), od, 0, 0, 0);
    od = __builtin_amdgcn_mfma_f32_32x32x16_bf16(pa2, FA_PK(l2, h2), od, 0, 0, 0);
    od = __builtin_amdgcn_mfma_f32_32x32x16_bf16(pa3, FA_PK(l3, h3), od, 0, 0, 0);
#undef FA_PK
}
struct Desc {
    const gbf* Q; int ldq;
    const gbf* K; int ldk;
    const gbf* V; int ldv;
    int row0a, nta, row0b, NT;
    const gbf* G; int ldg;
    gbf* O; int ldo;
    int r0, wr0; const gf32* rpb;
    int hsa, hsb;
};
template <int N> __device__ __forceinline__ void wait_bar() {
    if constexpr (N == 0) asm volatile("s_waitcnt vmcnt(0) lgkmcnt(0)\n\ts_barrier" ::: "memory");
    else if constexpr (N == 2) asm volatile("s_waitcnt vmcnt(2) lgkmcnt(0)\n\ts_barrier" ::: "memory");
    else if constexpr (N == 5) asm volatile("s_waitcnt vmcnt(5) lgkmcnt(0)\n\ts_barrier" ::: "memory");
    else static_assert(N == 0, "wait_bar count");
}
template <int N> __device__ __forceinline__ void wait_bar2() {
    if constexpr (N == 0) asm volatile("s_waitcnt vmcnt(0) lgkmcnt(0)\n\ts_barrier" ::: "memory");
    else if constexpr (N == 1) asm volatile("s_waitcnt vmcnt(1) lgkmcnt(0)\n\ts_barrier" ::: "memory");
    else if constexpr (N == 2) asm volatile("s_waitcnt vmcnt(2) lgkmcnt(0)\n\ts_barrier" ::: "memory");
    else if constexpr (N == 5) asm volatile("s_waitcnt vmcnt(5) lgkmcnt(0)\n\ts_barrier" ::: "memory");
    else static_assert(N == 0, "wait_bar2 count");
}
template <int MODE, unsigned L0 = 0xFFFFu, unsigned L1 = 0xFFFFu> __device__ __forceinline__ void partial_sm(f32x16& p0, f32x16& p1, float& m_reg, float& alpha) {
    if constexpr (MODE == 1) {
#pragma unroll
        for (int r = 0; r < 16; ++r) { p0[r] *= NASCALE; p1[r] *= NASCALE; }
    }
    float pmax = -3.0e38f;
#pragma unroll
    for (int r = 0; r < 16; ++r) if ((L0 >> r) & 1u) pmax = fmaxf(pmax, p0[r]);
#pragma unroll
    for (int r = 0; r < 16; ++r) if ((L1 >> r) & 1u) pmax = fmaxf(pmax, p1[r]);
    { auto rr = __builtin_amdgcn_permlane32_swap(__float_as_uint(pmax), __float_as_uint(pmax), false, false); pmax = fmaxf(__uint_as_float(rr[0]), __uint_as_float(rr[1])); }
    if (__builtin_expect(__all(pmax - m_reg <= THRL), 1)) alpha = 1.f;
    else { const float mn = fmaxf(m_reg, pmax); alpha = __builtin_amdgcn_exp2f(m_reg - mn); m_reg = mn; }
#pragma unroll
    for (int r = 0; r < 16; ++r) { if ((L0 >> r) & 1u) p0[r] = __builtin_amdgcn_exp2f(p0[r] - m_reg); else p0[r] = 0.f; if ((L1 >> r) & 1u) p1[r] -= m_reg; }
}
template <unsigned L0 = 0xFFFFu, unsigned L1 = 0xFFFFu>
__device__ __forceinline__ void finish_sm(f32x16& p0, f32x16& p1, float alpha, float& l_reg, bf16x8& pa0, bf16x8& pa1, bf16x8& pa2, bf16x8& pa3) {
#pragma unroll
    for (int r = 0; r < 16; ++r) { if ((L1 >> r) & 1u) p1[r] = __builtin_amdgcn_exp2f(p1[r]); else p1[r] = 0.f; }
    float ps = 0.f;
#pragma unroll
    for (int r = 0; r < 16; ++r) if ((L0 >> r) & 1u) ps += p0[r];
#pragma unroll
    for (int r = 0; r < 16; ++r) if ((L1 >> r) & 1u) ps += p1[r];
    { auto rr = __builtin_amdgcn_permlane32_swap(__float_as_uint(ps), __float_as_uint(ps), false, false); ps = __uint_as_float(rr[0]) + __uint_as_float(rr[1]); }
    l_reg = l_reg * alpha + ps;
#define FA_PK4(P, BASE, OUT) do { unsigned a0 = cvtpk(P[BASE + 0], P[BASE + 1]), a1 = cvtpk(P[BASE + 2], P[BASE + 3]); \
    unsigned b0_ = cvtpk(P[BASE + 4], P[BASE + 5]), b1_ = cvtpk(P[BASE + 6], P[BASE + 7]); \
    auto r0_ = __builtin_amdgcn_permlane32_swap(a0, b0_, false, false); auto r1_ = __builtin_amdgcn_permlane32_swap(a1, b1_, false, false); \
    u32x4 w_ = {r0_[0], r1_[0], r0_[1], r1_[1]}; OUT = __builtin_bit_cast(bf16x8, w_); } while (0)
    FA_PK4(p0, 0, pa0); FA_PK4(p0, 8, pa1); FA_PK4(p1, 0, pa2); FA_PK4(p1, 8, pa3);
#undef FA_PK4
}
template <unsigned L0, unsigned L1> __device__ __forceinline__ void bias_win(f32x16& p0, f32x16& p1, const LAS float* brow, int cs, int hi) {
#pragma unroll
    for (int r = 0; r < 16; ++r) { const int kc = crow(r, hi);
        if ((L0 >> r) & 1u) p0[r] = ((unsigned)(kc - cs) < 16u) ? p0[r] + brow[kc] : -30000.f;
        if ((L1 >> r) & 1u) p1[r] = ((unsigned)(kc + 32 - cs) < 16u) ? p1[r] + brow[kc + 32] : -30000.f; }
}
template <int N> __device__ __forceinline__ void wait_barn() { asm volatile("s_waitcnt vmcnt(%0) lgkmcnt(0)\n\ts_barrier" :: "n"(N) : "memory"); }
template <int DQK, int DV, int MODE, int S, int NHU = 1>
__device__ __forceinline__ void unit_pipe(LAS unsigned char* lds, const Desc& d) {
    constexpr int RB = DQK * 2, KB1 = 64 * RB, VB1 = 64 * DV * 2, KB = NHU * KB1, VB = NHU * VB1, SLOT = KB + VB, KP = KB / 8192, VP = VB / 8192, NCB = DV / 32, NK = DQK / 16, NPIECE = KP + VP;
    constexpr int DK = S - 1, DVV = S - 2, WSTEADY = DVV * NPIECE;
    static_assert(S >= 2 && WSTEADY < 64 && S * SLOT + 2048 + NHU * 1920 + 16 <= LDS_BYTES && (NHU == 1 || NHU == 4), "ring geometry");
    const int tid = tid_op(), wid = __builtin_amdgcn_readfirstlane(tid >> 6), lane = tid & 63, r32 = lane & 31, hi = lane >> 5;
    const int hl = (NHU > 1) ? (wid >> 1) : 0, wrow0 = (NHU > 1) ? (wid & 1) * 32 : wid * 32;
    LAS float* wsf = (LAS float*)(lds + S * SLOT) + wid * 64;
    LAS float* rpbs = (LAS float*)(lds + S * SLOT + 2048) + hl * 480;
    unsigned koff[KP], voff[VP], koffb[KP], voffb[VP];
#pragma unroll
    for (int i = 0; i < KP; ++i) { const int pp = (wid * KP + i) * 1024 + lane * 16, hh = pp / KB1, p = pp % KB1, row = p / RB, cs = (p % RB) >> 4, c = cs ^ ((row >> 1) & 7);
        koff[i] = (unsigned)((hh * d.hsa + row) * d.ldk + c * 8) * 2u; koffb[i] = (unsigned)(hh * (d.hsb - d.hsa) * d.ldk) * 2u; }
#pragma unroll
    for (int i = 0; i < VP; ++i) { const int pp = (wid * VP + i) * 1024 + lane * 16, hh = pp / VB1, p = pp % VB1, st = p >> 9, q = p & 511, kk = (st / NCB) * 8 + (q >> 6), c = (st % NCB) * 32 + ((q & 63) >> 1);
        const int k = (kk & ~0xC) | ((kk & 4) << 1) | ((kk & 8) >> 1); voff[i] = (unsigned)((hh * d.hsa + k) * d.ldv + c) * 2u; voffb[i] = (unsigned)(hh * (d.hsb - d.hsa) * d.ldv) * 2u; }
    int qr_row = 0, qc = 0, rs = 0, cs = 0;
    if constexpr (MODE == 2) {
        qr_row = d.r0 + ((NHU > 1) ? 0 : (wid >> 1)); qc = (wid & 1) * 32 + r32; rs = min(max(qr_row - 4, 0), 24); cs = min(max(qc - 8, 0), 48);
        for (int i = tid; i < NHU * 15 * 31; i += NTHREADS) ((LAS float*)(lds + S * SLOT + 2048))[(i / 465) * 480 + i % 465] = d.rpb[i] * LOG2E;
    }
#define FP_ACT(t) ((MODE != 2) || (t) >= d.nta || (d.wr0 + (t) >= rs && d.wr0 + (t) <= rs + 7))
#define FP_VAR(t) ((MODE == 2 && (t) < d.nta) ? 1 + (wid & 1) : 0)
#define FP_PSM(P0, P1, al, t, v) do { if ((v) == 0) partial_sm<MODE>(P0, P1, m_reg, al); \
        else { const LAS float* brow_ = rpbs + (d.wr0 + (t) - qr_row + 7) * 31 - qc + 15; \
               if ((v) == 1) { bias_win<0xFFFFu, 0x000Fu>(P0, P1, brow_, cs, hi); partial_sm<MODE, 0xFFFFu, 0x000Fu>(P0, P1, m_reg, al); } \
               else          { bias_win<0xF000u, 0xFFFFu>(P0, P1, brow_, cs, hi); partial_sm<MODE, 0xF000u, 0xFFFFu>(P0, P1, m_reg, al); } } } while (0)
#define FP_FSM(P0, P1, al, v) do { if ((v) == 0) finish_sm(P0, P1, al, l_reg, pa0, pa1, pa2, pa3); else if ((v) == 1) finish_sm<0xFFFFu, 0x000Fu>(P0, P1, al, l_reg, pa0, pa1, pa2, pa3); \
        else finish_sm<0xF000u, 0xFFFFu>(P0, P1, al, l_reg, pa0, pa1, pa2, pa3); } while (0)
#define FP_ROW(t) (((t) < d.nta) ? d.row0a + 64 * (t) : d.row0b + 64 * ((t) - d.nta))
#define FP_DMAK(t) do { const int t_ = (t); const GAS char* kb_ = (const GAS char*)(d.K + (size_t)FP_ROW(t_) * d.ldk); const int s_ = t_ % S; const unsigned sb_ = (t_ < d.nta) ? 0u : 1u; \
        _Pragma("unroll") for (int i_ = 0; i_ < KP; ++i_) __builtin_amdgcn_global_load_lds((const GAS unsigned*)(kb_ + (koff[i_] + sb_ * koffb[i_])), (LAS unsigned*)(lds + s_ * KB + (wid * KP + i_) * 1024), 16, 0, 0); } while (0)
#define FP_DMAV(t) do { const int t_ = (t); const GAS char* vb_ = (const GAS char*)(d.V + (size_t)FP_ROW(t_) * d.ldv); const int s_ = t_ % S; const unsigned sb_ = (t_ < d.nta) ? 0u : 1u; \
        _Pragma("unroll") for (int i_ = 0; i_ < VP; ++i_) __builtin_amdgcn_global_load_lds((const GAS unsigned*)(vb_ + (voff[i_] + sb_ * voffb[i_])), (LAS unsigned*)(lds + S * KB + s_ * VB + (wid * VP + i_) * 1024), 16, 0, 0); } while (0)
#pragma unroll
    for (int s = -DK; s < 0; ++s) { FP_DMAK(s + DK); if (s + DVV >= 0) FP_DMAV(s + DVV); }
    bf16x8 qr[NK];
    { const gbf* Qw = d.Q + (size_t)(hl * d.hsa + wrow0 + r32) * d.ldq + hi * 8;
#pragma unroll
      for (int d0 = 0; d0 < NK; ++d0) qr[d0] = *(const GAS bf16x8*)(Qw + d0 * 16); }
    float m_reg = -1e30f, l_reg = 0.f;
    f32x16 o[NCB];
#pragma unroll
    for (int i = 0; i < NCB; ++i) o[i] = f32x16{};
    const int vbase = (int)(unsigned)(size_t)(lds + S * KB + hl * VB1) + v_rd_base(lane);
    const int ksw = ((r32 >> 1) & 7);
    const int NT = d.NT;
#define FP_QKT(P0, P1, t) do { const LAS unsigned char* Ks_ = lds + ((t) % S) * KB + hl * KB1; P0 = f32x16{}; P1 = f32x16{}; \
        _Pragma("unroll") for (int d0 = 0; d0 < NK; ++d0) { const int cb_ = ((2 * d0 + hi) ^ ksw) << 4; \
            const bf16x8 b0_ = *(const LAS bf16x8*)(Ks_ + r32 * RB + cb_), b1_ = *(const LAS bf16x8*)(Ks_ + (32 + r32) * RB + cb_); \
            P0 = __builtin_amdgcn_mfma_f32_32x32x16_bf16(b0_, qr[d0], P0, 0, 0, 0); P1 = __builtin_amdgcn_mfma_f32_32x32x16_bf16(b1_, qr[d0], P1, 0, 0, 0); } } while (0)
#define FP_PV(t) do { const int vb_ = vbase + ((t) % S) * VB; pv_one<NCB, 0>(o[0], vb_, pa0, pa1, pa2, pa3); pv_one<NCB, 1>(o[1], vb_, pa0, pa1, pa2, pa3); \
        if constexpr (NCB == 4) { pv_one<NCB, 2>(o[2], vb_, pa0, pa1, pa2, pa3); pv_one<NCB, 3>(o[3], vb_, pa0, pa1, pa2, pa3); } } while (0)
#define FP_RESC(a) do { if (__any((a) < 1.f)) { if (hi == 0) wsf[r32] = (a); asm volatile("s_waitcnt lgkmcnt(0)" ::: "memory"); \
        _Pragma("unroll") for (int dd = 0; dd < NCB; ++dd) _Pragma("unroll") for (int r = 0; r < 16; ++r) o[dd][r] *= wsf[crow(r, hi)]; } } while (0)
#define FP_ENDWAIT(j) do { if ((j) + DK < NT) wait_barn<WSTEADY>(); else wait_barn<0>(); } while (0)
#define FP_STEP(C0, C1, alC, Pv0, Pv1, alP, j) do { \
        if ((j) + DK < NT) FP_DMAK((j) + DK); \
        if ((j) + DVV < NT) FP_DMAV((j) + DVV); \
        __builtin_amdgcn_sched_barrier(0); \
        const bool actC_ = FP_ACT(j); \
        if (actC_) { FP_QKT(C0, C1, j); } \
        FP_FSM(Pv0, Pv1, alP, varP); __builtin_amdgcn_sched_barrier(0); \
        if (actP) { FP_PV((j) - 1); } \
        const int varC_ = FP_VAR(j); \
        if (actC_) { FP_PSM(C0, C1, alC, j, varC_); FP_RESC(alC); } \
        else { _Pragma("unroll") for (int r = 0; r < 16; ++r) { C0[r] = 0.f; C1[r] = -30000.f; } alC = 1.f; }     \
        actP = actC_; varP = varC_; \
        FP_ENDWAIT(j); } while (0)
    f32x16 pA0, pA1, pB0, pB1; float alA = 1.f, alB = 1.f; bf16x8 pa0, pa1, pa2, pa3;
    wait_barn<WSTEADY>();
    if (DK < NT) FP_DMAK(DK);
    if (DVV < NT) FP_DMAV(DVV);
    bool actP = FP_ACT(0);
    int varP = FP_VAR(0);
    if (actP) { FP_QKT(pA0, pA1, 0); FP_PSM(pA0, pA1, alA, 0, varP); }
    else {
#pragma unroll
        for (int r = 0; r < 16; ++r) { pA0[r] = 0.f; pA1[r] = -30000.f; } }
    FP_ENDWAIT(0);
    for (int j = 1; j + 1 < NT; j += 2) {
        FP_STEP(pB0, pB1, alB, pA0, pA1, alA, j);
        FP_STEP(pA0, pA1, alA, pB0, pB1, alB, j + 1);
    }
    FP_STEP(pB0, pB1, alB, pA0, pA1, alA, NT - 1);
    FP_FSM(pB0, pB1, alB, varP); __builtin_amdgcn_sched_barrier(0);
    if (actP) { FP_PV(NT - 1); }
    if (hi == 0) wsf[32 + r32] = l_reg;
    wait_barn<0>();
    {
        constexpr int RS = DV + 8, CPR = DV / 8, NCHL = 32 * CPR / 64;
        LAS bf16_t* st = (LAS bf16_t*)(lds + wid * (32 * RS * 2));
        const gbf* Gw = d.G + (size_t)wrow0 * d.ldg + hl * DV; gbf* Ow = d.O + (size_t)wrow0 * d.ldo + hl * DV;
        u32x4 gv[NCHL];
#pragma unroll
        for (int i = 0; i < NCHL; ++i) { const int idx = i * 64 + lane, row = idx / CPR, cc = idx % CPR; gv[i] = *(const GAS u32x4*)(Gw + (size_t)row * d.ldg + cc * 8); }
#pragma unroll
        for (int r = 0; r < 16; ++r) { const float rl = __builtin_amdgcn_rcpf(wsf[32 + crow(r, hi)]);
#pragma unroll
            for (int dd = 0; dd < NCB; ++dd) st[crow(r, hi) * RS + dd * 32 + r32] = (bf16_t)f2bf(o[dd][r] * rl); }
        asm volatile("s_waitcnt lgkmcnt(0)" ::: "memory");
#pragma unroll
        for (int i = 0; i < NCHL; ++i) { const int idx = i * 64 + lane, row = idx / CPR, cc = idx % CPR;
            f32x4 va, vb, ga, gb; unpk8(*(const LAS u32x4*)(st + row * RS + cc * 8), va, vb); unpk8(gv[i], ga, gb);
            *(GAS u32x4*)(Ow + (size_t)row * d.ldo + cc * 8) = pk8(va * ga, vb * gb); }
    }
    asm volatile("s_waitcnt lgkmcnt(0)\n\ts_barrier" ::: "memory");
#undef FP_ROW
#undef FP_ACT
#undef FP_VAR
#undef FP_PSM
#undef FP_FSM
#undef FP_DMAK
#undef FP_DMAV
#undef FP_QKT
#undef FP_PV
#undef FP_RESC
#undef FP_ENDWAIT
#undef FP_STEP
}
}

__device__ __forceinline__ void phase_attn_fast(const Params& p, int l, unsigned char* lds_, int gid, int G) {
    LAS unsigned char* lds = (LAS unsigned char*)lds_;
    gu8* ws = wsb();
    const gbf* P = (const gbf*)(ws + WS_P); const gbf* KM = (const gbf*)(ws + WS_KM); const gbf* VM = (const gbf*)(ws + WS_VM); const gbf* QM = (const gbf*)(ws + WS_QM);
    const gbf* NK = (const gbf*)(ws + WS_NK); const gbf* NV = (const gbf*)(ws + WS_NV); const gbf* NQ = (const gbf*)(ws + WS_NQ);
    gbf* AB = (gbf*)(ws + WS_AB);
    const gf32* rpb = pin(I_RPB) + (size_t)l * 16 * 15 * 31;
    const int vcu = (G % 8 == 0) ? (gid % 8) * (G / 8) + gid / 8 : gid;
    const bool split = (l == 0 && G == 256); const int a = gid - 32;
    __syncthreads();
    if (split && gid < 32) { weight_transposes(lds_, TR_PER_L, 2 * TR_PER_L, gid * NWAVES + (tid_op() >> 6), 32 * NWAVES); __syncthreads(); return; }
    {
        const int tid = tid_op(), lane = tid & 63, off = split ? 32 : 0;
        const gbf* GT = (const gbf*)(ws + WS_GT);
        for (int t = (gid - off) * NWAVES + (tid >> 6); t < NB * 1024; t += (G - off) * NWAVES) {
            const int b = t >> 10, ch = t & 1023; const gbf* gr = GT + ((size_t)b * 1024 + ch) * KP4;
            float acc = 0.f;
#pragma unroll
            for (int jj = 0; jj < 4; ++jj) { f32x4 va, vb; unpk8(*(const GAS u32x4*)(gr + lane * 8 + 512 * jj), va, vb); acc += (va[0] - va[1]) + (va[2] - va[3]) + (vb[0] - vb[1]) + (vb[2] - vb[3]); }
            acc = wave_sum(acc) * 0.02209708691207961f;
            if (lane == 0) { const size_t r = (size_t)b * SEQ + SEQ / 2; const float g = bf2f(P[r * PP + C_GFN + ch]); AB[r * ABW + 3072 + ch] = (bf16_t)f2bf(acc * g); }
        }
    }
    const int m_first = split ? (a % 8) * 28 + a / 8 : vcu, m_step = split ? (a < 32 ? 224 + a - m_first : 256) : G;
    for (int rep = 0; rep < (PROBE_DUP == 50 ? 2 : 1); ++rep)
    for (int u = m_first; u < NB * 8 * 8; u += m_step) { const int b = u >> 6, h = (u >> 3) & 7, qb = u & 7; const size_t q0 = (size_t)b * SEQ + qb * 256;
        const int lat0 = (b * 8 + h) * SEQ, ctx0 = NB * 8 * SEQ + (b * 8 + h) * CTXL;
        fa::Desc d{QM + (size_t)(lat0 + qb * 256) * 192, 192, KM, 192, VM, 128, ctx0, 4, lat0, 36, P + q0 * PP + C_GML + h * 128, PP, AB + q0 * ABW + 1024 + h * 128, ABW, 0, 0, nullptr, 0, 0};
        fa::unit_pipe<192, 128, 0, 3>(lds, d); }
    int na_b, na_e, na_st;
    if (G != 256) { na_b = gid; na_e = NB * 16 * 8; na_st = G; }
    else if (split) { na_b = (a >= 96) ? (a - 96) * 4 : 0; na_e = (a >= 96) ? na_b + 4 : 0; na_st = 1; }
    else { na_b = gid < 64 ? 0 : gid < 192 ? (gid - 64) * 3 : 384 + (gid - 192) * 2; na_e = gid < 64 ? 0 : gid < 192 ? na_b + 3 : na_b + 2; na_st = 1; }
    for (int rep = 0; rep < (PROBE_DUP == 51 ? 2 : 1); ++rep)
    for (int u = na_b; u < na_e; u += na_st) {
        const int b = u >> 7, h0 = ((u >> 5) & 3) * 4, r = u & 31, rs = min(max(r - 4, 0), 24); const size_t q0 = (size_t)b * SEQ + r * 64;
        const int lat0 = (b * 16 + h0) * SEQ, ctx0 = NB * 16 * SEQ + (b * 16 + h0) * CTXL;
        fa::Desc d{NQ + (size_t)(lat0 + r * 64) * 64, 64, NK, 64, NV, 64, lat0 + rs * 64, 8, ctx0, 12, P + q0 * PP + C_GNA + h0 * 64, PP, AB + q0 * ABW + 2048 + h0 * 64, ABW,
                   r, rs, rpb + h0 * 15 * 31, SEQ, CTXL};
        fa::unit_pipe<64, 64, 2, 2, 4>(lds, d); }
    if (l == 0) {
        const int x0 = split ? 64 : G / 2, x1 = split ? 64 : G / 2 + 32;
        for (int u = gid - x0; u >= 0 && u < NB * 8; u += G) { const int b = u >> 3, h = u & 7; const size_t q0 = (size_t)NLAT + b * CTXL; const int ctx0 = NB * 8 * SEQ + (b * 8 + h) * CTXL;
            fa::Desc d{QM + (size_t)ctx0 * 192, 192, KM, 192, VM, 128, ctx0, 4, 0, 4, P + q0 * PP + C_GML + h * 128, PP, AB + q0 * ABW + 1024 + h * 128, ABW, 0, 0, nullptr, 0, 0};
            fa::unit_pipe<192, 128, 0, 3>(lds, d); }
        for (int u = gid - x1; u >= 0 && u < NB * 16; u += G) { const int b = u >> 4, h = u & 15; const size_t q0 = (size_t)NLAT + b * CTXL; const int ctx0 = NB * 16 * SEQ + (b * 16 + h) * CTXL;
            fa::Desc d{NQ + (size_t)ctx0 * 64, 64, NK, 64, NV, 64, ctx0, 4, 0, 4, P + q0 * PP + C_GNA + h * 64, PP, AB + q0 * ABW + 2048 + h * 64, ABW, 0, 0, nullptr, 0, 0};
            fa::unit_pipe<64, 64, 0, 4>(lds, d); }
    }
    __syncthreads();
}


#define XB_TMO      128
#define XB_XCNT(j)  (256  + 64 * (j))
#define XB_XSUB(j)  (1280 + 64 * (j))
#define XB_XGEN(j)  (2304 + 64 * (j))
#define XB_TOP      3328
#define XB_TOPGEN   3392
#define XCD_BAR_WORDS 3456
#define XB_SPIN_CAP (1u << 18)
__device__ __forceinline__ unsigned xb_ld(unsigned* p)              { return __hip_atomic_load(p, __ATOMIC_RELAXED, __HIP_MEMORY_SCOPE_AGENT); }
__device__ __forceinline__ unsigned xb_add(unsigned* p, unsigned v) { return __hip_atomic_fetch_add(p, v, __ATOMIC_RELAXED, __HIP_MEMORY_SCOPE_AGENT); }
__device__ __forceinline__ unsigned xb_xcc_id() { return (unsigned)__builtin_amdgcn_s_getreg((3 << 11) | 20) & 0xFu; }
#define XB_SPIN(cond, bar) do { unsigned _sp = 0; while (cond) { __builtin_amdgcn_s_sleep(1); \
    if ((++_sp & 255u) == 0u) { if (xb_ld(&(bar)[XB_TMO])) break; if (_sp > XB_SPIN_CAP) { atomicAdd(&(bar)[XB_TMO], 1u); break; } } } } while (0)
struct XcdBarrier { unsigned* bar; unsigned x; volatile LAS unsigned* st; };
__device__ __forceinline__ XcdBarrier xcd_barrier_post(unsigned* bar, volatile LAS unsigned* st) {
    XcdBarrier b; b.bar = bar; b.x = xb_xcc_id(); b.st = st;
    if (threadIdx.x == 0) (void)xb_add(&bar[XB_XCNT(b.x)], 1u);
    return b;
}
__device__ __forceinline__ void xcd_barrier_complete(unsigned* bar, unsigned x, unsigned& nloc, unsigned& nx) {
    const unsigned G = gridDim.x * gridDim.y * gridDim.z;
    unsigned sum, cnt, mine, sp = 0u;
    for (;;) {
        sum = 0u; cnt = 0u; mine = 0u;
#pragma unroll
        for (unsigned j = 0; j < 16; ++j) { const unsigned c = xb_ld(&bar[XB_XCNT(j)]); sum += c; cnt += (c > 0u) ? 1u : 0u; mine = (j == x) ? c : mine; }
        if (sum == G) break;
        __builtin_amdgcn_s_sleep(1);
        if ((++sp & 255u) == 0u) { if (xb_ld(&bar[XB_TMO])) break; if (sp > XB_SPIN_CAP) { atomicAdd(&bar[XB_TMO], 1u); break; } }
    }
    nloc = mine > 0u ? mine : 1u; nx = cnt > 0u ? cnt : 1u;
}
__device__ __forceinline__ void xcd_barrier(const XcdBarrier& b) {
    asm volatile("s_waitcnt vmcnt(0)" ::: "memory");
    __syncthreads();
    if (threadIdx.x == 0) {
        unsigned* bar = b.bar;
        __builtin_amdgcn_s_waitcnt(0);
        unsigned nloc = b.st[0], nx = b.st[1];
        if (nloc == 0u) { xcd_barrier_complete(bar, b.x, nloc, nx); b.st[0] = nloc; b.st[1] = nx; }
        const unsigned old = xb_add(&bar[XB_XSUB(b.x)], 1u);
        const unsigned gen = old / nloc;
        if (old + 1u == (gen + 1u) * nloc) {
            __builtin_amdgcn_fence(__ATOMIC_RELEASE, "agent");
            asm volatile("s_waitcnt vmcnt(0)" ::: "memory");
            const unsigned og = xb_add(&bar[XB_TOP], 1u);
            const unsigned tg = og / nx;
            if (og + 1u == (tg + 1u) * nx) xb_add(&bar[XB_TOPGEN], 1u);
            else XB_SPIN(xb_ld(&bar[XB_TOPGEN]) == tg, bar);
            __builtin_amdgcn_fence(__ATOMIC_ACQUIRE, "agent");
            xb_add(&bar[XB_XGEN(b.x)], 1u);
            asm volatile("s_waitcnt vmcnt(0)" ::: "memory");
        } else {
            XB_SPIN(xb_ld(&bar[XB_XGEN(b.x)]) == gen, bar);
            __builtin_amdgcn_fence(__ATOMIC_ACQUIRE, "agent");
            asm volatile("s_waitcnt vmcnt(0)" ::: "memory");
        }
    }
    __syncthreads();
}

#define WSB(off) (wsb() + (off))
__global__ void __launch_bounds__(NTHREADS, 2) fwd_megakernel(Params p) {
    extern __shared__ __attribute__((aligned(16))) unsigned char lds[];
    cg::grid_group grid = cg::this_grid();
    const int gid_ = blockIdx.x, G_ = gridDim.x;
    auto sop = [](int v) { asm volatile("" : "+s"(v)); return v; };
#define gid sop(gid_)
#define G sop(G_)

    { volatile LAS unsigned* st0 = (volatile LAS unsigned*)((LAS unsigned char*)lds + LDS_BYTES - 16); if (threadIdx.x < 4) st0[threadIdx.x] = 0u; __syncthreads(); }
    (void)xcd_barrier_post((unsigned*)(wsb() + WS_BAR), (volatile LAS unsigned*)((LAS unsigned char*)lds + LDS_BYTES - 16));
    if (wsb() == nullptr) grid.sync();
#define GSYNC() xcd_barrier(XcdBarrier{(unsigned*)(wsb() + WS_BAR), xb_xcc_id(), (volatile LAS unsigned*)((LAS unsigned char*)lds + LDS_BYTES - 16)})
    for (int rep = 0; rep < (PROBE_DUP == 0 ? 2 : 1); ++rep) { phase0(p, lds, gid, G); GSYNC(); }

    for (int rep = 0; rep < (PROBE_DUP == 1 ? 2 : 1); ++rep) { phase_uprep0(p, gid, G); GSYNC(); }
    for (int l = 0; l < DEPTH; ++l) {
        const int nq = (l == 0) ? NROW : NLAT;
        for (int rep = 0; rep < ((PROBE_DUP == 2 || PROBE_DUP == 3) ? 2 : 1); ++rep) {
            const gbf* WinT = (const gbf*)WSB(WS_WIN) + (size_t)l * NP * KP2; gbf* U = (gbf*)WSB(WS_U); gbf* P = (gbf*)WSB(WS_P);
            const EpiInProj E{P, 0, (gbf*)WSB(WS_NK), (gbf*)WSB(WS_NV), (gbf*)WSB(WS_NQ), (gbf*)WSB(WS_MG)};
            if (l == 0 && G == 256) {
                __syncthreads();
                { fg::SchedIn0 S{U, WinT, G, gid, 0, 11}; fg::gemm((LAS unsigned char*)lds, KP2, KP2, DM, S, E); }
                __syncthreads();
                GSYNC();
                if (gid < 64) { fg::SchedIn0 S{U, WinT, G, gid, 11, 12}; fg::gemm((LAS unsigned char*)lds, KP2, KP2, DM, S, E); __syncthreads(); }
                else phase_c1(p, l, NROW, gid - 64, G - 64);
                GSYNC();
            } else {
                gemm_run(lds, GemmJob{U, KP2, WinT, KP2, nq, NP, DM}, E, gid, G);
                GSYNC();
                if (l == 0) phase_c1(p, l, NROW, gid, G);
                else if (gid < 40) gemm_run(lds, GemmJob{(const gbf*)WSB(WS_U) + (size_t)NLAT * KP2, KP2, (const gbf*)WSB(WS_WIN) + (size_t)l * NP * KP2, KP2, NCTX, KVC_P, DM},
                                            EpiInProjC1{(gbf*)WSB(WS_P), (gbf*)WSB(WS_NK), (gbf*)WSB(WS_KM), (gf32*)WSB(WS_SSQ)}, gid, 40);
                else phase_c1(p, l, NLAT, gid - 40, G - 40);
                GSYNC();
            }
        }
        for (int rep = 0; rep < (PROBE_DUP == 4 ? 2 : 1); ++rep) {
            __syncthreads();
            { SchedC2 S{(const gbf*)WSB(WS_P), (const gbf*)WSB(WS_WUKV) + (size_t)l * 2048 * 256, (const gbf*)WSB(WS_WUQ) + (size_t)l * 1536 * 512, (const gbf*)WSB(WS_DC), nq / 256, l == 0 ? 32 : 0, G, gid};
              EpiC2 E{(gbf*)WSB(WS_KM), (gbf*)WSB(WS_VM), (gbf*)WSB(WS_QM), (gbf*)WSB(WS_GT), (gbf*)WSB(WS_GTC), (const gf32*)WSB(WS_RKV), (const gf32*)WSB(WS_RQ), (const gf32*)WSB(WS_ROPE), l == 1 ? (const gf32*)WSB(WS_SSQ) : (const gf32*)nullptr};
              fg::gemm_multi((LAS unsigned char*)lds, S, E); }
            __syncthreads();
            GSYNC();
        }
        for (int rep = 0; rep < (PROBE_DUP == 5 ? 2 : 1); ++rep) {
        phase_attn_fast(p, l, lds, gid, G);
        for (int rep2 = 0; rep2 < (PROBE_DUP == 52 ? 2 : 1); ++rep2)
        gemm_fast_z(lds, MapF2{(const gbf*)WSB(WS_DN), (const gbf*)WSB(WS_GT), KP4}, KP4, KP4, 2 * SEQ, SEQ / 512, 4, NB, EpiF2M{(gbf*)WSB(WS_AB), (const gbf*)WSB(WS_P), 0, SEQ},
                    (G != 256) ? (gid < 64 ? gid : -1) : (l == 0) ? ((gid >= 64 && gid < 128) ? gid - 64 : -1) : (gid < 64 ? gid : -1), 64);
        if (l == 0) gemm_fast_z(lds, MapF2{(const gbf*)WSB(WS_DNC), (const gbf*)WSB(WS_GTC), 2 * CTXL}, 2 * CTXL, 2 * CTXL, 2 * CTXL, 1, 4, NB, EpiF2{(gbf*)WSB(WS_AB), (const gbf*)WSB(WS_P), NLAT, CTXL}, gid - (G == 256 ? 96 : G / 2 + 96), G);
        GSYNC();
        }
        const gbf* WpT = (const gbf*)WSB(WS_WP) + (size_t)l * 4 * 2048 * KP1; const gbf* WoT = (const gbf*)WSB(WS_WO) + (size_t)l * 2048 * KP2;
        const int NC = G / 8;
        for (int rep = 0; rep < (PROBE_DUP == 6 ? 2 : 1); ++rep) {
          __syncthreads();
          { fg::SchedBranch S{(const gbf*)WSB(WS_AB), WpT, NLAT / 256, DM / 256, G, gid, 0};
            fg::gemm((LAS unsigned char*)lds, ABW, KP1, 1024, S, EpiChain{(gbf*)WSB(WS_MB), (const gbf*)WSB(WS_MG), 0}); }
          __syncthreads();
          GSYNC();
        }
        for (int rep = 0; rep < (PROBE_DUP == 7 ? 2 : 1); ++rep) {
          if (l == 0) {
            __syncthreads();
            const int NH = (G >= 128) ? 2 * NC : 0;
            if (NH == 0 && gid < NC) { fg::SchedBranch S{(const gbf*)WSB(WS_AB), WpT, NCTX / 256, DM / 256, NC, gid, NLAT / 256};
                            fg::gemm((LAS unsigned char*)lds, ABW, KP1, 1024, S, EpiChain{(gbf*)WSB(WS_MB), (const gbf*)WSB(WS_MG), NLAT}); }
            else if (gid < NH) { fg::SchedBranchH S{(const gbf*)WSB(WS_AB), WpT, NCTX / 256, DM / 256, gid, NLAT / 256};
                            fg::gemm((LAS unsigned char*)lds, ABW, KP1, 1024, S, EpiChainH{(gbf*)WSB(WS_MB), (const gbf*)WSB(WS_MG), NLAT, (gf32*)WSB(WS_MF), (unsigned*)WSB(WS_BAR) + HC_FLAG0}); }
            else { const int nf = NH ? NH : NC; fg::Sched<fg::MapPlain> S{fg::MapPlain{(const gbf*)WSB(WS_MB), KP2, WoT, KP2}, NLAT / 256, DM / 256, 1, G - nf, gid - nf};
                   fg::gemm((LAS unsigned char*)lds, KP2, KP2, DM, S, EpiOut{(gf32*)WSB(WS_Y), 0}); }
            __syncthreads();
          } else gemm_run(lds, GemmJob{(const gbf*)WSB(WS_MB), KP2, WoT, KP2, NLAT, DM, DM}, EpiOut{(gf32*)WSB(WS_Y), 0}, gid, G);
          GSYNC();
        }
        for (int rep = 0; rep < (PROBE_DUP == 8 ? 2 : 1); ++rep) {
          if (l == 0) {
            if (gid < NC) gemm_run(lds, GemmJob{(const gbf*)WSB(WS_MB) + (size_t)NLAT * KP2, KP2, WoT, KP2, NCTX, DM, DM}, EpiOut{(gf32*)WSB(WS_Y), NLAT}, gid, NC);
            else phase_final(p, l, 0, NLAT, gid - NC, G - NC);
            GSYNC();
            phase_final(p, l, NLAT, NROW, gid, G);
            GSYNC();
          } else {
            phase_final(p, l, 0, NLAT, gid, G);
            if (rep + 1 < (PROBE_DUP == 8 ? 2 : 1)) GSYNC();
          }
        }
    }
}
#undef gid
#undef G

extern "C" void kernel_launch(void* const* d_in, const int* in_sizes, int n_in, void* d_out, int out_size, void* d_ws, size_t ws_size, hipStream_t stream) {
    static int grid_blocks = 0;
    if (grid_blocks == 0) {
        if (n_in != 20 || out_size != NLAT * DM || ws_size < WS_END) { fprintf(stderr, "kernel_launch: unexpected shapes (n_in %d out %d ws %zu, need ws >= %zu)\n", n_in, out_size, ws_size, (size_t)WS_END); grid_blocks = -1; return; }
        int dev = 0, cus = 0, per_cu = 0;
        hipGetDevice(&dev);
        hipDeviceGetAttribute(&cus, hipDeviceAttributeMultiprocessorCount, dev);
        if (hipFuncSetAttribute((const void*)fwd_megakernel, hipFuncAttributeMaxDynamicSharedMemorySize, LDS_BYTES) != hipSuccess) { fprintf(stderr, "kernel_launch: hipFuncSetAttribute failed\n"); grid_blocks = -1; return; }
        if (hipOccupancyMaxActiveBlocksPerMultiprocessor(&per_cu, (const void*)fwd_megakernel, NTHREADS, LDS_BYTES) != hipSuccess || per_cu < 1) { fprintf(stderr, "kernel_launch: occupancy query failed (%d)\n", per_cu); grid_blocks = -1; return; }
        grid_blocks = cus;
        fprintf(stderr, "kernel_launch: cus %d per_cu %d grid %d\n", cus, per_cu, grid_blocks);
    }
    if (grid_blocks < 0) return;
    if (hipMemsetAsync((char*)d_ws + WS_BAR, 0, 16384, stream) != hipSuccess) { fprintf(stderr, "kernel_launch: hipMemsetAsync of the barrier words failed\n"); return; }
    Params p{};
    for (int i = 0; i < 20; ++i) p.in[i] = (const gf32*)d_in[i];
    p.out = (gf32*)d_out; p.ws = (gu8*)d_ws;
    void* args[] = {&p};
    hipError_t e = hipLaunchCooperativeKernel((const void*)fwd_megakernel, dim3(grid_blocks), dim3(NTHREADS), args, LDS_BYTES, stream);
    if (e != hipSuccess) fprintf(stderr, "kernel_launch: cooperative launch failed: %s (grid %d)\n", hipGetErrorString(e), grid_blocks);
}
```

Before: 2.707 ms.

## Pipeline MLA attention across wave groups, move gate GEMM into C2 phase, rebalance transposes

Several changes land together. The MLA flash-attention loop gets a new ping-pong variant in which two wave groups alternate QK^T and PV phases with split barriers and software-pipelined LDS reads. The layer-0 merge-gate input-projection tile moves out of the conv phase and into the C2 multi-GEMM schedule (job 4, sigmoid epilogue), so phase_c1 now runs on all workgroups. Weight transposes for the later projection weights are deferred into the attention phase on spare workgroups. Row loads in phase_c1 are prefetched one row ahead, and some loads and stores switch between nontemporal and regular. The aim is more overlap and better load balance, at the cost of more complex scheduling and possible contention in the phases that now take on extra work.

```diff
diff --git a/kernel.hip b/kernel.hip
--- a/kernel.hip
+++ b/kernel.hip
@@ -581,8 +581,14 @@
 };
 
 struct EpiC2 {
-    gbf* KM; gbf* VM; gbf* QM; gbf* GT; gbf* GTC; const gf32* RKV; const gf32* RQ; const gf32* rope; const gf32* SSQ;
+    gbf* KM; gbf* VM; gbf* QM; gbf* GT; gbf* GTC; const gf32* RKV; const gf32* RQ; const gf32* rope; const gf32* SSQ; gbf* MG;
     __device__ __forceinline__ void apply(const fg::UnitM& u, int row, int col, f32x4 a, f32x4 b) const {
+        if (u.job == 4) {
+#pragma unroll
+            for (int i = 0; i < 4; ++i) { a[i] = sigmoidf_(fminf(fmaxf(a[i], -30.f), 30.f)); b[i] = sigmoidf_(fminf(fmaxf(b[i], -30.f), 30.f)); }
+            const int cc = col - C_MG; __builtin_nontemporal_store(pk8(a, b), (GAS u32x4*)(MG + mg_off(cc >> 11, row, cc & 2047)));
+            return;
+        }
         if (u.job == 0) {
             const int h = col >> 8, jj = col & 255; float s;
             if (SSQ != nullptr && row >= NLAT) { const f32x4 s0 = *(const GAS f32x4*)(SSQ + (size_t)(row - NLAT) * 8), s1 = *(const GAS f32x4*)(SSQ + (size_t)(row - NLAT) * 8 + 4);
@@ -612,8 +618,17 @@
 };
 struct SchedC2 {
     const gbf* P; const gbf* WukvT; const gbf* WuqT; const gbf* DC; int nq_tiles, n3, G, c;
+    const gbf* U; const gbf* WinT; int n4;
     __device__ __forceinline__ bool next(int i, fg::UnitM& u) const {
-        int L = i * G + c; const int n0 = (NROW / 256) * 8, n1 = nq_tiles * 6, n2 = 16 * 2 * 8;
+        const int n0 = (NROW / 256) * 8, n1 = nq_tiles * 6, n2 = 16 * 2 * 8;
+        int L;
+        if (n4 == 0) L = i * G + c;
+        else if (c < n4) {
+            if (i == 0) { fg::Unit t; fg::SchedIn0 S0{U, WinT, 256, c, 11, 12}; (void)S0.next(0, t);
+                u.job = 4; u.pm = t.pm; u.pn = t.pn; u.z = 0; u.lda = KP2; u.ldb = KP2; u.nt = DM / 64; u.A = t.A; u.B = t.B; return true; }
+            if (i > 1) return false;
+            L = c;
+        } else { L = n4 + i * (G - n4) + (c - n4); }
         if (L < n0) { u.job = 0; u.pm = L >> 3; u.pn = L & 7; u.z = 0; u.lda = PP; u.ldb = 256; u.nt = 4;
             u.A = (const GAS char*)(P + (size_t)u.pm * 256 * PP + C_CKV); u.B = (const GAS char*)(WukvT + (size_t)u.pn * 256 * 256); return true; }
         L -= n0;
@@ -632,6 +647,7 @@
 struct TrItem { const gf32* W; gbf* WT; const gf32* ks; int N, ldt, k0, n0, nd0; };
 constexpr int TR_IN = 32 * 634, TR_KV = 4 * 64, TR_Q = 8 * 48, TR_P = 16 * 64, TR_O = 32 * 64;
 constexpr int TR_PER_L = TR_IN + TR_KV + TR_Q + 4 * TR_P + TR_O;
+constexpr int TR_X0 = TR_IN + TR_KV + TR_Q;
 __device__ __forceinline__ TrItem tr_decode(int it) {
     gu8* ws = wsb();
     const int l = it / TR_PER_L; int r = it % TR_PER_L;
@@ -660,15 +676,15 @@
     }
     __builtin_amdgcn_fence(__ATOMIC_RELEASE, "wavefront"); asm volatile("s_waitcnt lgkmcnt(0)" ::: "memory");
 }
-__device__ __forceinline__ void tr_store(const TrItem& t, int lane, const float* scr) {
+template <bool NT_ST> __device__ __forceinline__ void tr_store(const TrItem& t, int lane, const float* scr) {
     const int c = lane & 7;
 #pragma unroll
     for (int j = 0; j < 4; ++j) { const int n = (lane >> 3) + 8 * j; const float* s = scr + (8 * c) * 33 + n;
         u32x4 o; o.x = pk2(s[0 * 33], s[1 * 33]); o.y = pk2(s[2 * 33], s[3 * 33]); o.z = pk2(s[4 * 33], s[5 * 33]); o.w = pk2(s[6 * 33], s[7 * 33]);
-        __builtin_nontemporal_store(o, (GAS u32x4*)(t.WT + (size_t)(t.nd0 + n) * t.ldt + t.k0 + 8 * c)); }
+        if constexpr (NT_ST) __builtin_nontemporal_store(o, (GAS u32x4*)(t.WT + (size_t)(t.nd0 + n) * t.ldt + t.k0 + 8 * c)); else *(GAS u32x4*)(t.WT + (size_t)(t.nd0 + n) * t.ldt + t.k0 + 8 * c) = o; }
     asm volatile("s_waitcnt lgkmcnt(0)" ::: "memory");
 }
-__device__ __forceinline__ void weight_transposes(unsigned char* lds, int beg, int end, int gw, int ngw) {
+template <bool NT_ST = true> __device__ __forceinline__ void weight_transposes(unsigned char* lds, int beg, int end, int gw, int ngw) {
     const int tid = tid_op(), lane = tid & 63, wid = tid >> 6;
     float* scr = (float*)lds + wid * (64 * 33);
     int it = beg + gw;
@@ -681,7 +697,7 @@
         const int nit = it + ngw; const bool more = nit < end;
         TrItem nx = cur;
         if (more) { nx = tr_decode(nit); tr_load(nx, v, lane); }
-        tr_store(cur, lane, scr);
+        tr_store<NT_ST>(cur, lane, scr);
         if (!more) break;
         cur = nx; it = nit;
     }
@@ -705,7 +721,7 @@
             float a0 = 0.f, a1 = 0.f, a2 = 0.f, a3 = 0.f, a4 = 0.f;
 #pragma unroll 8
             for (int k = wid * 256; k < wid * 256 + 256; ++k) {
-                const float w = W[(size_t)k * 6144];
+                const float w = __builtin_nontemporal_load(W + (size_t)k * 6144);
                 a0 = fmaf(sv[k], w, a0); a1 = fmaf(sv[2048 + k], w, a1); a2 = fmaf(sv[4096 + k], w, a2); a3 = fmaf(sv[6144 + k], w, a3); a4 = fmaf(sv[8192 + k], w, a4);
             }
             part[(wid * 5 + 0) * 64 + lane] = a0; part[(wid * 5 + 1) * 64 + lane] = a1; part[(wid * 5 + 2) * 64 + lane] = a2; part[(wid * 5 + 3) * 64 + lane] = a3; part[(wid * 5 + 4) * 64 + lane] = a4;
@@ -737,7 +753,7 @@
         for (long i = gt; i < (long)2 * 192 * DM / 8; i += NT) { const int l = (int)(i / (192 * DM / 8)); const long r = i % (192 * DM / 8);
             *(GAS u32x4*)((gbf*)(ws + WS_WIN) + (size_t)l * NP * KP2 + (size_t)(320 + r / (DM / 8)) * KP2 + (r % (DM / 8)) * 8) = (u32x4){0u, 0u, 0u, 0u}; }
     }
-    weight_transposes(lds, 0, (G == 256) ? TR_PER_L : 2 * TR_PER_L, gid * NWAVES + wid, G * NWAVES);
+    weight_transposes<false>(lds, 0, (G == 256) ? TR_X0 : 2 * TR_PER_L, gid * NWAVES + wid, G * NWAVES);
 }
 
 __device__ __forceinline__ void u_row(const f32x4 (&v)[8], float rstd, const gf32* gpre, const gf32* mod  , gbf* urow, int lane) {
@@ -756,7 +772,7 @@
         const int mr = (r < NLAT) ? (r >> 11) : 4;
         f32x4 v[8]; float s = 0.f;
 #pragma unroll
-        for (int j = 0; j < 8; ++j) { v[j] = *(const GAS f32x4*)(xr + 4 * lane + 256 * j); s += v[j][0] * v[j][0] + v[j][1] * v[j][1] + v[j][2] * v[j][2] + v[j][3] * v[j][3]; }
+        for (int j = 0; j < 8; ++j) { v[j] = __builtin_nontemporal_load((const GAS f32x4*)(xr + 4 * lane + 256 * j)); s += v[j][0] * v[j][0] + v[j][1] * v[j][1] + v[j][2] * v[j][2] + v[j][3] * v[j][3]; }
         const float rstd = rsqrtf(wave_sum(s) * (1.0f / DM) + EPS);
         u_row(v, rstd, pin(I_GPRE), mod0 + (size_t)mr * 6144, U + (size_t)r * KP2, lane);
     }
@@ -816,41 +832,60 @@
 #pragma unroll
     for (int j = 0; j < 4; ++j) { const int c = 4 * lane + 256 * j; w0[j] = *(const GAS f32x4*)(cw + c); w1[j] = *(const GAS f32x4*)(cw + 1024 + c); w2[j] = *(const GAS f32x4*)(cw + 2048 + c); }
     auto seqpos = [](int r, int& t, int& slen) { if (r < NLAT) { t = r & (SEQ - 1); slen = SEQ; } else { t = (r - NLAT) & (CTXL - 1); slen = CTXL; } };
-    f32x4 zp[4], zc[4], zn[4];
+    struct RowIn { u32x2 ckv, q0, q1, cb[4], gc[4], zc_[4], zx_[4]; unsigned short x; float rc, rsn; };
+    auto ldrow = [&](int r, RowIn& R) {
+        const gbf* pr = P + (size_t)r * PP;
+        const bool full = (r < NLAT) || (l == 0);
+        const bool okn = (r + 1 < NROW) && ((r + 1 < NLAT) || (l == 0));
+#pragma unroll
+        for (int j = 0; j < 4; ++j) { const int c = 4 * lane + 256 * j;
+            if (okn) { R.zc_[j] = *(const GAS u32x2*)(pr + PP + C_CC + c); R.zx_[j] = *(const GAS u32x2*)(pr + PP + C_CX + c); } else { R.zc_[j] = (u32x2){0u, 0u}; R.zx_[j] = (u32x2){0u, 0u}; } }
+        R.ckv = *(const GAS u32x2*)(pr + C_CKV + 4 * lane);
+        R.q0 = (u32x2){0u, 0u}; R.q1 = (u32x2){0u, 0u};
+        if (full) { R.q0 = *(const GAS u32x2*)(pr + C_QL + 4 * lane); R.q1 = *(const GAS u32x2*)(pr + C_QL + 256 + 4 * lane);
+#pragma unroll
+            for (int j = 0; j < 4; ++j) { const int c = 4 * lane + 256 * j; R.cb[j] = *(const GAS u32x2*)(pr + C_CB + c); R.gc[j] = *(const GAS u32x2*)(pr + C_GCV + c); } }
+        else {
+#pragma unroll
+            for (int j = 0; j < 4; ++j) { R.cb[j] = (u32x2){0u, 0u}; R.gc[j] = (u32x2){0u, 0u}; } }
+        R.x = pr[C_KR + lane];
+        R.rc = 1.f; R.rsn = 0.f;
+        if (r < NLAT) { const int tt = r & (SEQ - 1), pos = (lane < 32) ? (tt >> 6) : (tt & 63), f = lane & 15; R.rc = rope[(pos * 16 + f) * 2]; R.rsn = rope[(pos * 16 + f) * 2 + 1]; }
+    };
+    f32x4 zp[4], zc[4];
     { int t, slen; seqpos(rbeg, t, slen); const bool full0 = (rbeg < NLAT) || (l == 0);
       c1_loadz(P + (size_t)(rbeg - 1) * PP, full0 && t > 0, lane, zp); c1_loadz(P + (size_t)rbeg * PP, full0, lane, zc); (void)slen; }
+    RowIn cur, nx;
+    ldrow(rbeg, cur);
     for (int r = rbeg; r < rend; ++r) {
-        const gbf* pr = P + (size_t)r * PP;
         const bool full = (r < NLAT) || (l == 0);
         int t, slen; seqpos(r, t, slen);
-        c1_loadz(pr + PP, (r + 1 < NROW) && ((r + 1 < NLAT) || (l == 0)), lane, zn);
+        if (r + 1 < rend) ldrow(r + 1, nx); else nx = cur;
+        asm volatile("" ::: "memory");
         const float mp = (t > 0) ? 1.f : 0.f, mn = (t < slen - 1) ? 1.f : 0.f;
-        const u32x2 ckv = *(const GAS u32x2*)(pr + C_CKV + 4 * lane);
-        u32x2 q0 = {0u, 0u}, q1 = {0u, 0u}, cb[4], gc[4];
-        if (full) { q0 = *(const GAS u32x2*)(pr + C_QL + 4 * lane); q1 = *(const GAS u32x2*)(pr + C_QL + 256 + 4 * lane);
-#pragma unroll
-            for (int j = 0; j < 4; ++j) { const int c = 4 * lane + 256 * j; cb[j] = *(const GAS u32x2*)(pr + C_CB + c); gc[j] = *(const GAS u32x2*)(pr + C_GCV + c); } }
-        float x = bf2f(pr[C_KR + lane]);
-        float rc = 1.f, rsn = 0.f;
-        if (r < NLAT) { const int tt = r & (SEQ - 1), pos = (lane < 32) ? (tt >> 6) : (tt & 63), f = lane & 15; rc = rope[(pos * 16 + f) * 2]; rsn = rope[(pos * 16 + f) * 2 + 1]; }
-        { const f32x4 v = unpk4(ckv); const float s = wave_sum(v[0] * v[0] + v[1] * v[1] + v[2] * v[2] + v[3] * v[3]);
+        { const f32x4 v = unpk4(cur.ckv); const float s = wave_sum(v[0] * v[0] + v[1] * v[1] + v[2] * v[2] + v[3] * v[3]);
           if (lane == 0) RKV[r] = rsqrtf(s * (1.0f / 256.0f) + EPS); }
-        if (full) { const f32x4 v0 = unpk4(q0), v1 = unpk4(q1);
+        if (full) { const f32x4 v0 = unpk4(cur.q0), v1 = unpk4(cur.q1);
           const float s = wave_sum(v0[0] * v0[0] + v0[1] * v0[1] + v0[2] * v0[2] + v0[3] * v0[3] + v1[0] * v1[0] + v1[1] * v1[1] + v1[2] * v1[2] + v1[3] * v1[3]);
           if (lane == 0) RQ[r] = rsqrtf(s * (1.0f / 512.0f) + EPS); }
         {
+          float x = bf2f(cur.x);
           const float y = __shfl_xor(x, 16);
-          x = (lane & 16) ? (y * rsn + x * rc) : (x * rc - y * rsn);
+          x = (lane & 16) ? (y * cur.rsn + x * cur.rc) : (x * cur.rc - y * cur.rsn);
           const bf16_t o = (bf16_t)f2bf(x);
 #pragma unroll
           for (int h = 0; h < 8; ++h) KM[hm_row(r, h, 8) * 192 + 128 + lane] = o; }
+        f32x4 zn[4];
+#pragma unroll
+        for (int j = 0; j < 4; ++j) zn[j] = unpk4(cur.zc_[j]) * unpk4(cur.zx_[j]);
         if (full) {
 #pragma unroll
           for (int j = 0; j < 4; ++j) { const int c = 4 * lane + 256 * j;
-              const f32x4 o = (zp[j] * (w0[j] * mp) + zc[j] * w1[j] + zn[j] * (w2[j] * mn)) * unpk4(cb[j]) * unpk4(gc[j]);
+              const f32x4 o = (zp[j] * (w0[j] * mp) + zc[j] * w1[j] + zn[j] * (w2[j] * mn)) * unpk4(cur.cb[j]) * unpk4(cur.gc[j]);
               *(GAS u32x2*)(AB + (size_t)r * ABW + c) = pk4(o); } }
 #pragma unroll
         for (int j = 0; j < 4; ++j) { zp[j] = zc[j]; zc[j] = zn[j]; }
+        cur = nx;
     }
 }
 
@@ -874,6 +909,39 @@
     od = __builtin_amdgcn_mfma_f32_32x32x16_bf16(pa3, FA_PK(l3, h3), od, 0, 0, 0);
 #undef FA_PK
 }
+template <int NCB, int D0> __device__ __forceinline__ void pv_reads(s16x4 (&v)[8], int vb) {
+    constexpr int KS = 2 * NCB * 512, HF = NCB * 512, B = D0 * 512;
+    v[0] = tr_read<B + 0 * KS>(vb); v[1] = tr_read<B + 0 * KS + HF>(vb); v[2] = tr_read<B + 1 * KS>(vb); v[3] = tr_read<B + 1 * KS + HF>(vb);
+    v[4] = tr_read<B + 2 * KS>(vb); v[5] = tr_read<B + 2 * KS + HF>(vb); v[6] = tr_read<B + 3 * KS>(vb); v[7] = tr_read<B + 3 * KS + HF>(vb);
+}
+__device__ __forceinline__ void pv_mma(f32x16& od, const s16x4 (&v)[8], bf16x8 pa0, bf16x8 pa1, bf16x8 pa2, bf16x8 pa3) {
+#define FA_PK(L, H) (bf16x8){L[0], L[1], L[2], L[3], H[0], H[1], H[2], H[3]}
+    od = __builtin_amdgcn_mfma_f32_32x32x16_bf16(pa0, FA_PK(v[0], v[1]), od, 0, 0, 0);
+    od = __builtin_amdgcn_mfma_f32_32x32x16_bf16(pa1, FA_PK(v[2], v[3]), od, 0, 0, 0);
+    od = __builtin_amdgcn_mfma_f32_32x32x16_bf16(pa2, FA_PK(v[4], v[5]), od, 0, 0, 0);
+    od = __builtin_amdgcn_mfma_f32_32x32x16_bf16(pa3, FA_PK(v[6], v[7]), od, 0, 0, 0);
+#undef FA_PK
+}
+template <int NCB> __device__ __forceinline__ void pv_all(f32x16* o, int vb, bf16x8 pa0, bf16x8 pa1, bf16x8 pa2, bf16x8 pa3) {
+    s16x4 va[8], vb2[8];
+    pv_reads<NCB, 0>(va, vb);
+    pv_reads<NCB, 1>(vb2, vb);
+    asm volatile("s_waitcnt lgkmcnt(8)" ::: "memory"); __builtin_amdgcn_sched_barrier(0);
+    pv_mma(o[0], va, pa0, pa1, pa2, pa3);
+    if constexpr (NCB == 4) {
+        pv_reads<NCB, 2>(va, vb);
+        asm volatile("s_waitcnt lgkmcnt(8)" ::: "memory"); __builtin_amdgcn_sched_barrier(0);
+        pv_mma(o[1], vb2, pa0, pa1, pa2, pa3);
+        pv_reads<NCB, 3>(vb2, vb);
+        asm volatile("s_waitcnt lgkmcnt(8)" ::: "memory"); __builtin_amdgcn_sched_barrier(0);
+        pv_mma(o[2], va, pa0, pa1, pa2, pa3);
+        asm volatile("s_waitcnt lgkmcnt(0)" ::: "memory"); __builtin_amdgcn_sched_barrier(0);
+        pv_mma(o[3], vb2, pa0, pa1, pa2, pa3);
+    } else {
+        asm volatile("s_waitcnt lgkmcnt(0)" ::: "memory"); __builtin_amdgcn_sched_barrier(0);
+        pv_mma(o[1], vb2, pa0, pa1, pa2, pa3);
+    }
+}
 struct Desc {
     const gbf* Q; int ldq;
     const gbf* K; int ldk;
@@ -937,8 +1005,28 @@
         if ((L0 >> r) & 1u) p0[r] = ((unsigned)(kc - cs) < 16u) ? p0[r] + brow[kc] : -30000.f;
         if ((L1 >> r) & 1u) p1[r] = ((unsigned)(kc + 32 - cs) < 16u) ? p1[r] + brow[kc + 32] : -30000.f; }
 }
+template <int NK, int RB> __device__ __forceinline__ void qkt_pp(f32x16& P0, f32x16& P1, const LAS unsigned char* Ks, const bf16x8 (&qr)[NK], int r32, int hi, int ksw) {
+    bf16x8 k0[3], k1[3];
+    P0 = f32x16{}; P1 = f32x16{};
+    const int kbase = (int)(unsigned)(size_t)Ks + r32 * RB;
+#define QK_LD(dd) do { const int a_ = kbase + ((((2 * (dd)) + hi) ^ ksw) << 4); \
+        asm volatile("ds_read_b128 %0, %1" : "=v"(k0[(dd) % 3]) : "v"(a_)); asm volatile("ds_read_b128 %0, %1 offset:%2" : "=v"(k1[(dd) % 3]) : "v"(a_), "n"(32 * RB)); } while (0)
+    QK_LD(0); QK_LD(1);
+#pragma unroll
+    for (int d0 = 0; d0 < NK; ++d0) {
+        if (d0 + 2 < NK) { QK_LD(d0 + 2); asm volatile("s_waitcnt lgkmcnt(4)" : "+v"(k0[d0 % 3]), "+v"(k1[d0 % 3])); }
+        else if (d0 + 1 < NK) asm volatile("s_waitcnt lgkmcnt(2)" : "+v"(k0[d0 % 3]), "+v"(k1[d0 % 3]));
+        else asm volatile("s_waitcnt lgkmcnt(0)" : "+v"(k0[d0 % 3]), "+v"(k1[d0 % 3]));
+        P0 = __builtin_amdgcn_mfma_f32_32x32x16_bf16(k0[d0 % 3], qr[d0], P0, 0, 0, 0); P1 = __builtin_amdgcn_mfma_f32_32x32x16_bf16(k1[d0 % 3], qr[d0], P1, 0, 0, 0);
+        __builtin_amdgcn_sched_barrier(0);
+    }
+#undef QK_LD
+}
 template <int N> __device__ __forceinline__ void wait_barn() { asm volatile("s_waitcnt vmcnt(%0) lgkmcnt(0)\n\ts_barrier" :: "n"(N) : "memory"); }
-template <int DQK, int DV, int MODE, int S, int NHU = 1>
+#ifndef PP_GSHIFT
+#define PP_GSHIFT 2
+#endif
+template <int DQK, int DV, int MODE, int S, int NHU = 1, bool PP = false>
 __device__ __forceinline__ void unit_pipe(LAS unsigned char* lds, const Desc& d) {
     constexpr int RB = DQK * 2, KB1 = 64 * RB, VB1 = 64 * DV * 2, KB = NHU * KB1, VB = NHU * VB1, SLOT = KB + VB, KP = KB / 8192, VP = VB / 8192, NCB = DV / 32, NK = DQK / 16, NPIECE = KP + VP;
     constexpr int DK = S - 1, DVV = S - 2, WSTEADY = DVV * NPIECE;
@@ -1007,7 +1095,35 @@
         else { _Pragma("unroll") for (int r = 0; r < 16; ++r) { C0[r] = 0.f; C1[r] = -30000.f; } alC = 1.f; }     \
         actP = actC_; varP = varC_; \
         FP_ENDWAIT(j); } while (0)
-    f32x16 pA0, pA1, pB0, pB1; float alA = 1.f, alB = 1.f; bf16x8 pa0, pa1, pa2, pa3;
+    bf16x8 pa0, pa1, pa2, pa3;
+    if constexpr (PP) {
+#define FP_BARPL() asm volatile("s_waitcnt lgkmcnt(0)\n\ts_barrier" ::: "memory")
+    const int g = (wid >> PP_GSHIFT) & 1;
+    f32x16 pC0, pC1; float alC = 1.f; bool actP = false; int varP = 0;
+    wait_barn<WSTEADY>();
+    if (g) { if (DK < NT) FP_DMAK(DK); if (DVV < NT) FP_DMAV(DVV); FP_BARPL(); }
+    for (int j = 0; ; ++j) {
+        const bool actC_ = (j < NT) && FP_ACT(j);
+        __builtin_amdgcn_s_setprio(1);
+        if (actC_) { qkt_pp<NK, RB>(pC0, pC1, lds + (j % S) * KB + hl * KB1, qr, r32, hi, ksw); }
+        if (j > 0 && actP) { pv_all<NCB>(o, vbase + ((j - 1) % S) * VB, pa0, pa1, pa2, pa3); }
+        __builtin_amdgcn_s_setprio(0);
+        __builtin_amdgcn_sched_barrier(0);
+        if (g) { FP_ENDWAIT(j); } else FP_BARPL();
+        if (j == NT) break;
+        if (g) { if (j + 1 + DK < NT) FP_DMAK(j + 1 + DK); if (j + 1 + DVV < NT) FP_DMAV(j + 1 + DVV); }
+        else { if (j + DK < NT) FP_DMAK(j + DK); if (j + DVV < NT) FP_DMAV(j + DVV); }
+        __builtin_amdgcn_sched_barrier(0);
+        const int varC_ = FP_VAR(j);
+        if (actC_) { FP_PSM(pC0, pC1, alC, j, varC_); FP_RESC(alC); FP_FSM(pC0, pC1, alC, varC_); }
+        actP = actC_; varP = varC_; (void)varP;
+        __builtin_amdgcn_sched_barrier(0);
+        if (!g) { FP_ENDWAIT(j); } else FP_BARPL();
+    }
+    if (!g) FP_BARPL();
+#undef FP_BARPL
+    } else {
+    f32x16 pA0, pA1, pB0, pB1; float alA = 1.f, alB = 1.f;
     wait_barn<WSTEADY>();
     if (DK < NT) FP_DMAK(DK);
     if (DVV < NT) FP_DMAV(DVV);
@@ -1025,6 +1141,7 @@
     FP_STEP(pB0, pB1, alB, pA0, pA1, alA, NT - 1);
     FP_FSM(pB0, pB1, alB, varP); __builtin_amdgcn_sched_barrier(0);
     if (actP) { FP_PV(NT - 1); }
+    }
     if (hi == 0) wsf[32 + r32] = l_reg;
     wait_barn<0>();
     {
@@ -1070,7 +1187,8 @@
     const int vcu = (G % 8 == 0) ? (gid % 8) * (G / 8) + gid / 8 : gid;
     const bool split = (l == 0 && G == 256); const int a = gid - 32;
     __syncthreads();
-    if (split && gid < 32) { weight_transposes(lds_, TR_PER_L, 2 * TR_PER_L, gid * NWAVES + (tid_op() >> 6), 32 * NWAVES); __syncthreads(); return; }
+    if (split && gid < 32) { weight_transposes(lds_, TR_X0, TR_PER_L + TR_X0, gid * NWAVES + (tid_op() >> 6), 32 * NWAVES); __syncthreads(); return; }
+    if (l == 1 && G == 256 && gid >= 192) { weight_transposes(lds_, TR_PER_L + TR_X0, 2 * TR_PER_L, (gid - 192) * NWAVES + (tid_op() >> 6), 64 * NWAVES); __syncthreads(); }
     {
         const int tid = tid_op(), lane = tid & 63, off = split ? 32 : 0;
         const gbf* GT = (const gbf*)(ws + WS_GT);
@@ -1088,7 +1206,7 @@
     for (int u = m_first; u < NB * 8 * 8; u += m_step) { const int b = u >> 6, h = (u >> 3) & 7, qb = u & 7; const size_t q0 = (size_t)b * SEQ + qb * 256;
         const int lat0 = (b * 8 + h) * SEQ, ctx0 = NB * 8 * SEQ + (b * 8 + h) * CTXL;
         fa::Desc d{QM + (size_t)(lat0 + qb * 256) * 192, 192, KM, 192, VM, 128, ctx0, 4, lat0, 36, P + q0 * PP + C_GML + h * 128, PP, AB + q0 * ABW + 1024 + h * 128, ABW, 0, 0, nullptr, 0, 0};
-        fa::unit_pipe<192, 128, 0, 3>(lds, d); }
+        fa::unit_pipe<192, 128, 0, 3, 1, true>(lds, d); }
     int na_b, na_e, na_st;
     if (G != 256) { na_b = gid; na_e = NB * 16 * 8; na_st = G; }
     else if (split) { na_b = (a >= 96) ? (a - 96) * 4 : 0; na_e = (a >= 96) ? na_b + 4 : 0; na_st = 1; }
@@ -1104,7 +1222,7 @@
         const int x0 = split ? 64 : G / 2, x1 = split ? 64 : G / 2 + 32;
         for (int u = gid - x0; u >= 0 && u < NB * 8; u += G) { const int b = u >> 3, h = u & 7; const size_t q0 = (size_t)NLAT + b * CTXL; const int ctx0 = NB * 8 * SEQ + (b * 8 + h) * CTXL;
             fa::Desc d{QM + (size_t)ctx0 * 192, 192, KM, 192, VM, 128, ctx0, 4, 0, 4, P + q0 * PP + C_GML + h * 128, PP, AB + q0 * ABW + 1024 + h * 128, ABW, 0, 0, nullptr, 0, 0};
-            fa::unit_pipe<192, 128, 0, 3>(lds, d); }
+            fa::unit_pipe<192, 128, 0, 3, 1, true>(lds, d); }
         for (int u = gid - x1; u >= 0 && u < NB * 16; u += G) { const int b = u >> 4, h = u & 15; const size_t q0 = (size_t)NLAT + b * CTXL; const int ctx0 = NB * 16 * SEQ + (b * 16 + h) * CTXL;
             fa::Desc d{NQ + (size_t)ctx0 * 64, 64, NK, 64, NV, 64, ctx0, 4, 0, 4, P + q0 * PP + C_GNA + h * 64, PP, AB + q0 * ABW + 2048 + h * 64, ABW, 0, 0, nullptr, 0, 0};
             fa::unit_pipe<64, 64, 0, 4>(lds, d); }
@@ -1200,8 +1318,7 @@
                 { fg::SchedIn0 S{U, WinT, G, gid, 0, 11}; fg::gemm((LAS unsigned char*)lds, KP2, KP2, DM, S, E); }
                 __syncthreads();
                 GSYNC();
-                if (gid < 64) { fg::SchedIn0 S{U, WinT, G, gid, 11, 12}; fg::gemm((LAS unsigned char*)lds, KP2, KP2, DM, S, E); __syncthreads(); }
-                else phase_c1(p, l, NROW, gid - 64, G - 64);
+                phase_c1(p, l, NROW, gid, G);
                 GSYNC();
             } else {
                 gemm_run(lds, GemmJob{U, KP2, WinT, KP2, nq, NP, DM}, E, gid, G);
@@ -1215,8 +1332,9 @@
         }
         for (int rep = 0; rep < (PROBE_DUP == 4 ? 2 : 1); ++rep) {
             __syncthreads();
-            { SchedC2 S{(const gbf*)WSB(WS_P), (const gbf*)WSB(WS_WUKV) + (size_t)l * 2048 * 256, (const gbf*)WSB(WS_WUQ) + (size_t)l * 1536 * 512, (const gbf*)WSB(WS_DC), nq / 256, l == 0 ? 32 : 0, G, gid};
-              EpiC2 E{(gbf*)WSB(WS_KM), (gbf*)WSB(WS_VM), (gbf*)WSB(WS_QM), (gbf*)WSB(WS_GT), (gbf*)WSB(WS_GTC), (const gf32*)WSB(WS_RKV), (const gf32*)WSB(WS_RQ), (const gf32*)WSB(WS_ROPE), l == 1 ? (const gf32*)WSB(WS_SSQ) : (const gf32*)nullptr};
+            { SchedC2 S{(const gbf*)WSB(WS_P), (const gbf*)WSB(WS_WUKV) + (size_t)l * 2048 * 256, (const gbf*)WSB(WS_WUQ) + (size_t)l * 1536 * 512, (const gbf*)WSB(WS_DC), nq / 256, l == 0 ? 32 : 0, G, gid,
+                         (const gbf*)WSB(WS_U), (const gbf*)WSB(WS_WIN) + (size_t)l * NP * KP2, (l == 0 && G == 256) ? 64 : 0};
+              EpiC2 E{(gbf*)WSB(WS_KM), (gbf*)WSB(WS_VM), (gbf*)WSB(WS_QM), (gbf*)WSB(WS_GT), (gbf*)WSB(WS_GTC), (const gf32*)WSB(WS_RKV), (const gf32*)WSB(WS_RQ), (const gf32*)WSB(WS_ROPE), l == 1 ? (const gf32*)WSB(WS_SSQ) : (const gf32*)nullptr, (gbf*)WSB(WS_MG)};
               fg::gemm_multi((LAS unsigned char*)lds, S, E); }
             __syncthreads();
             GSYNC();
```

Result: no change. 2.670 ms (-1.4%).
